# Optimization experiments

Hardware: AMD Instinct MI355X
Metric: run time of the kernel (lower is better)

The kernel has to match this reference:

```python
"""One inference step of two layers of a conditioned hybrid autoregressive decoder.

Layer 0 (even): gated DeltaNet heads (mixer A) and dilated sliding-window softmax
heads (mixer B) side by side: one combined input projection whose columns are
partitioned among all head groups, one output projection over the concatenated
head outputs. Layer 1 (odd): short gated convolution mixer (mixer C).
Every layer is wrapped by a macaron pair of half-step SwiGLU FFNs. Every sub-layer
is pre-RMSNorm followed by adaLN (shift, scale, gate) from a per-sequence
conditioning vector; plain residual adds; one final RMSNorm. NoPE.

Inputs
  x_prompt (BATCH, SEQ, D_MODEL), x_sample (DEC_BATCH, DEC_SEQ, D_MODEL)
  c_prompt (BATCH, D_MODEL), c_sample (DEC_BATCH, D_MODEL)
  state_gdn_S       (N_EVEN, DEC_BATCH, A_HEADS, A_DK, A_DV)  delta-rule matrix state
  state_gdn_conv    (N_EVEN, DEC_BATCH, A_CONV-1, 3*A_WIDTH)  last pre-conv q/k/v rows
  cache_swa_kv_g{g} (N_EVEN, DEC_BATCH, min(W_g, PAST_LEN), 2, B_HPG, B_HD)  last W_g k/v rows
  state_sconv       (N_ODD, DEC_BATCH, C_CONV-1, C_WIDTH)     last conv-input rows
  followed by the weights.
Output tuple
  (y_prompt (BATCH, SEQ, D_MODEL), y_sample (DEC_BATCH, DEC_SEQ, D_MODEL),
   prompt_gdn_S (N_EVEN, BATCH, A_HEADS, A_DK, A_DV),
   prompt_gdn_conv (N_EVEN, BATCH, A_CONV-1, 3*A_WIDTH),
   prompt_swa_kv_g0..g2 (N_EVEN, BATCH, min(W_g, SEQ), 2, B_HPG, B_HD),
   prompt_sconv (N_ODD, BATCH, C_CONV-1, C_WIDTH),
   sample_gdn_S, sample_gdn_conv, sample_swa_kv_g0..g2, sample_sconv
   (same layouts as the corresponding state inputs, leading dim DEC_BATCH))
"""
import math
import jax, jax.numpy as jnp
from jax import lax

D_MODEL = 2048
BATCH = 2
SEQ = 4096
DEPTH = 2
DEC_BATCH = 8
DEC_SEQ = 4
PAST_LEN = 16384

N_EVEN = (DEPTH + 1) // 2
N_ODD = DEPTH // 2
A_DK = 128
A_DV = 128
A_HEADS = (5 * D_MODEL // 8) // A_DK
A_WIDTH = A_HEADS * A_DK
A_CONV = 4
A_CHUNK = 64
B_CONFIGS = ((128, 1), (512, 4), (2048, 16))
B_NGROUPS = len(B_CONFIGS)
B_HD = 64
B_HPG = (D_MODEL - A_WIDTH) // (B_NGROUPS * B_HD)
B_WIDTH = B_NGROUPS * B_HPG * B_HD
B_QBLOCK = 128
B_SCALE = B_HD ** -0.5
C_WIDTH = D_MODEL
C_CONV = 3
FFN_DIM = 5632
N_MOD = 9
EPS = 1e-6
IN0_DIM = 4 * A_WIDTH + 2 * A_HEADS + 3 * B_WIDTH
MIX0_DIM = A_WIDTH + B_WIDTH


def rms_norm(x, gain):
    xf = x.astype(jnp.float32)
    xf = xf * lax.rsqrt(jnp.mean(xf * xf, axis=-1, keepdims=True) + EPS)
    return xf.astype(x.dtype) * gain


def l2_normalize(x):
    xf = x.astype(jnp.float32)
    return xf * lax.rsqrt(jnp.sum(xf * xf, axis=-1, keepdims=True) + EPS)


def modulate(h, shift, scale):
    return h * (1.0 + scale[:, None, :]) + shift[:, None, :]


def swiglu(h, w_up, w_down):
    g, u = jnp.split(h @ w_up, 2, axis=-1)
    return (jax.nn.silu(g) * u) @ w_down


def causal_dwconv(x, buf, w):
    width = w.shape[0]
    L = x.shape[1]
    xp = jnp.concatenate([buf, x], axis=1)
    y = xp[:, 0:L] * w[0]
    for j in range(1, width):
        y = y + xp[:, j:j + L] * w[j]
    return y, xp[:, L:]


def gated_delta_chunked(q, k, v, g, beta, S0, chunk):
    f32 = jnp.float32
    bsz, L, H, K = q.shape
    V = v.shape[-1]
    n = L // chunk

    def blk(t):
        t = t.astype(f32).reshape((bsz, n, chunk, H) + t.shape[3:])
        return jnp.moveaxis(t, (1, 3), (0, 2))

    qc, kc, vc, gc, bc = blk(q), blk(k), blk(v), blk(g), blk(beta)
    gam = jnp.cumsum(gc, axis=-1)
    idx = jnp.arange(chunk)
    causal = idx[:, None] >= idx[None, :]
    strict = idx[:, None] > idx[None, :]
    diff = gam[..., :, None] - gam[..., None, :]
    decay = jnp.where(causal, jnp.exp(jnp.where(causal, diff, 0.0)), 0.0)
    kk = jnp.einsum('nbhik,nbhjk->nbhij', kc, kc)
    tri = jnp.where(strict, bc[..., :, None] * kk * decay, 0.0) + jnp.eye(chunk, dtype=f32)
    rhs = jnp.concatenate([vc * bc[..., None], kc * (bc * jnp.exp(gam))[..., None]], axis=-1)
    sol = lax.linalg.triangular_solve(tri, rhs, left_side=True, lower=True, unit_diagonal=True)
    u_val, w_key = sol[..., :V], sol[..., V:]
    qk = jnp.einsum('nbhik,nbhjk->nbhij', qc, kc) * decay
    q_dec = qc * jnp.exp(gam)[..., None]
    k_dec = kc * jnp.exp(gam[..., -1:] - gam)[..., None]
    g_tot = jnp.exp(gam[..., -1])

    def step(S, xs):
        u_i, w_i, qk_i, qd_i, kd_i, gt_i = xs
        u = u_i - jnp.einsum('bhck,bhkv->bhcv', w_i, S)
        o = jnp.einsum('bhck,bhkv->bhcv', qd_i, S) + jnp.einsum('bhij,bhjv->bhiv', qk_i, u)
        S = S * gt_i[..., None, None] + jnp.einsum('bhck,bhcv->bhkv', kd_i, u)
        return S, o

    S_fin, o = lax.scan(step, S0.astype(f32), (u_val, w_key, qk, q_dec, k_dec, g_tot))
    o = jnp.moveaxis(o, (0, 2), (1, 3)).reshape(bsz, L, H, V)
    return o, S_fin


def dilated_swa(q, k, v, kv_pasts, pos0):
    bsz, L = q.shape[:2]
    qb = math.gcd(L, B_QBLOCK)
    starts = jnp.arange(0, L, qb)
    outs, lses, new_kv = [], [], []
    for g, (win, dil) in enumerate(B_CONFIGS):
        qg = q[:, :, g]
        kv_new = jnp.stack([k[:, :, g], v[:, :, g]], axis=2)
        kv_past = kv_pasts[g]
        n_past = kv_past.shape[1]
        pad = jnp.zeros((bsz, win - n_past) + kv_new.shape[2:], kv_new.dtype)
        kv_full = jnp.concatenate([pad, kv_past, kv_new], axis=1)
        n_keys = win // dil + 1
        qi = jnp.arange(qb)[:, None]
        mi = jnp.arange(n_keys)[None, :]
        loc = win + qi - dil * mi

        def block(i0):
            kv_blk = lax.dynamic_slice_in_dim(kv_full, i0, win + qb, axis=1)
            kv_sel = kv_blk[:, loc]
            q_blk = lax.dynamic_slice_in_dim(qg, i0, qb, axis=1)
            s = jnp.einsum('bqhd,bqmhd->bhqm', q_blk, kv_sel[:, :, :, 0]).astype(jnp.float32) * B_SCALE
            valid = (pos0 + i0 + qi - dil * mi) >= 0
            s = jnp.where(valid, s, -jnp.inf)
            smax = jnp.max(s, axis=-1, keepdims=True)
            p = jnp.exp(s - smax)
            den = jnp.sum(p, axis=-1, keepdims=True)
            o = jnp.einsum('bhqm,bqmhd->bqhd', (p / den).astype(qg.dtype), kv_sel[:, :, :, 1])
            return o, (smax + jnp.log(den))[..., 0]

        o, lse = lax.map(block, starts)
        outs.append(jnp.moveaxis(o, 0, 1).reshape(bsz, L, B_HPG, B_HD))
        lses.append(jnp.transpose(lse, (1, 0, 3, 2)).reshape(bsz, L, B_HPG))
        keep = n_past if n_past > 0 else min(win, L)
        new_kv.append(jnp.concatenate([kv_past, kv_new], axis=1)[:, -keep:])
    alpha = jax.nn.softmax(jnp.stack(lses, axis=0), axis=0)
    y = jnp.concatenate([outs[g] * alpha[g][..., None].astype(outs[g].dtype) for g in range(B_NGROUPS)], axis=2)
    return y.reshape(bsz, L, B_WIDTH), new_kv


def even_mixer(h, pos0, S0, conv_buf, kv_pasts, w_in, conv_w, a_log, dt_bias, onorm, w_out):
    bsz, L, _ = h.shape
    proj = h @ w_in
    qkv_a, z_a, a_a, b_a, qkv_b = jnp.split(
        proj, [3 * A_WIDTH, 4 * A_WIDTH, 4 * A_WIDTH + A_HEADS, 4 * A_WIDTH + 2 * A_HEADS], axis=-1)
    qkv_a, new_conv = causal_dwconv(qkv_a, conv_buf, conv_w)
    qkv_a = jax.nn.silu(qkv_a).reshape(bsz, L, 3, A_HEADS, A_DK)
    q_a = l2_normalize(qkv_a[:, :, 0]) * (A_DK ** -0.5)
    k_a = l2_normalize(qkv_a[:, :, 1])
    v_a = qkv_a[:, :, 2]
    beta = jax.nn.sigmoid(b_a.astype(jnp.float32))
    g_log = -jnp.exp(a_log.astype(jnp.float32)) * jax.nn.softplus(a_a.astype(jnp.float32) + dt_bias.astype(jnp.float32))
    o_a, S_new = gated_delta_chunked(q_a, k_a, v_a, g_log, beta, S0, math.gcd(L, A_CHUNK))
    o_a = rms_norm(o_a.astype(h.dtype), onorm) * jax.nn.silu(z_a.reshape(bsz, L, A_HEADS, A_DV))
    qkv_b = qkv_b.reshape(bsz, L, 3, B_NGROUPS, B_HPG, B_HD)
    o_b, new_kv = dilated_swa(qkv_b[:, :, 0], qkv_b[:, :, 1], qkv_b[:, :, 2], kv_pasts, pos0)
    mix = jnp.concatenate([o_a.reshape(bsz, L, A_WIDTH), o_b], axis=-1) @ w_out
    return mix, S_new.astype(S0.dtype), new_conv, new_kv


def short_conv_mixer(h, conv_buf, w_in, conv_w, w_out):
    bg, cg, xt = jnp.split(h @ w_in, 3, axis=-1)
    y, new_buf = causal_dwconv(cg * xt, conv_buf, conv_w)
    return (bg * y) @ w_out, new_buf


def trunk(x, c, pos0, st_S, st_conv, st_kv, st_sc, p):
    new_S, new_conv, new_sc = [], [], []
    new_kv = [[] for _ in range(B_NGROUPS)]
    for l in range(DEPTH):
        mod = jax.nn.silu(c) @ p['ada_w'][l] + p['ada_b'][l]
        sh1, sc1, g1, sh2, sc2, g2, sh3, sc3, g3 = jnp.split(mod, N_MOD, axis=-1)
        h = modulate(rms_norm(x, p['ln_ffn1'][l]), sh1, sc1)
        x = x + 0.5 * g1[:, None, :] * swiglu(h, p['ffn_w_up'][l, 0], p['ffn_w_down'][l, 0])
        h = modulate(rms_norm(x, p['ln_mix'][l]), sh2, sc2)
        if l % 2 == 0:
            e = l // 2
            mix, S_e, conv_e, kv_e = even_mixer(
                h, pos0, st_S[e], st_conv[e], [kv[e] for kv in st_kv],
                p['w_in0'][e], p['gdn_conv_w'][e], p['gdn_a_log'][e], p['gdn_dt_bias'][e],
                p['gdn_onorm'][e], p['w_out0'][e])
            new_S.append(S_e)
            new_conv.append(conv_e)
            for gi in range(B_NGROUPS):
                new_kv[gi].append(kv_e[gi])
        else:
            o = l // 2
            mix, sc_o = short_conv_mixer(h, st_sc[o], p['sc_w_in'][o], p['sc_conv_w'][o], p['sc_w_out'][o])
            new_sc.append(sc_o)
        x = x + g2[:, None, :] * mix
        h = modulate(rms_norm(x, p['ln_ffn2'][l]), sh3, sc3)
        x = x + 0.5 * g3[:, None, :] * swiglu(h, p['ffn_w_up'][l, 1], p['ffn_w_down'][l, 1])
    y = rms_norm(x, p['ln_final'])
    return (y, jnp.stack(new_S), jnp.stack(new_conv), jnp.stack(new_kv[0]), jnp.stack(new_kv[1]),
            jnp.stack(new_kv[2]), jnp.stack(new_sc))


def setup_inputs(seed: int = 0) -> dict:
    key = jax.random.key(seed)
    ks = iter(jax.random.split(key, 40))
    f32 = jnp.float32

    def nrm(shape, scale):
        return jax.random.normal(next(ks), shape, f32) * scale

    D = D_MODEL
    dt = jnp.exp(jax.random.uniform(next(ks), (N_EVEN, A_HEADS), f32, math.log(1e-3), math.log(1e-1)))
    return {
        'x_prompt': nrm((BATCH, SEQ, D), 1.0),
        'x_sample': nrm((DEC_BATCH, DEC_SEQ, D), 1.0),
        'c_prompt': nrm((BATCH, D), 1.0),
        'c_sample': nrm((DEC_BATCH, D), 1.0),
        'state_gdn_S': nrm((N_EVEN, DEC_BATCH, A_HEADS, A_DK, A_DV), 0.5),
        'state_gdn_conv': nrm((N_EVEN, DEC_BATCH, A_CONV - 1, 3 * A_WIDTH), 1.0),
        'cache_swa_kv_g0': nrm((N_EVEN, DEC_BATCH, min(B_CONFIGS[0][0], PAST_LEN), 2, B_HPG, B_HD), 1.0),
        'cache_swa_kv_g1': nrm((N_EVEN, DEC_BATCH, min(B_CONFIGS[1][0], PAST_LEN), 2, B_HPG, B_HD), 1.0),
        'cache_swa_kv_g2': nrm((N_EVEN, DEC_BATCH, min(B_CONFIGS[2][0], PAST_LEN), 2, B_HPG, B_HD), 1.0),
        'state_sconv': nrm((N_ODD, DEC_BATCH, C_CONV - 1, C_WIDTH), 1.0),
        'ada_w': nrm((DEPTH, D, N_MOD * D), D ** -0.5),
        'ada_b': nrm((DEPTH, N_MOD * D), 0.02),
        'ln_ffn1': 1.0 + nrm((DEPTH, D), 0.05),
        'ln_mix': 1.0 + nrm((DEPTH, D), 0.05),
        'ln_ffn2': 1.0 + nrm((DEPTH, D), 0.05),
        'ln_final': 1.0 + nrm((D,), 0.05),
        'ffn_w_up': nrm((DEPTH, 2, D, 2 * FFN_DIM), D ** -0.5),
        'ffn_w_down': nrm((DEPTH, 2, FFN_DIM, D), FFN_DIM ** -0.5),
        'w_in0': nrm((N_EVEN, D, IN0_DIM), D ** -0.5),
        'gdn_conv_w': nrm((N_EVEN, A_CONV, 3 * A_WIDTH), A_CONV ** -0.5),
        'gdn_a_log': jnp.log(jax.random.uniform(next(ks), (N_EVEN, A_HEADS), f32, 1.0, 16.0)),
        'gdn_dt_bias': dt + jnp.log(-jnp.expm1(-dt)),
        'gdn_onorm': 1.0 + nrm((N_EVEN, A_DV), 0.05),
        'w_out0': nrm((N_EVEN, MIX0_DIM, D), MIX0_DIM ** -0.5),
        'sc_w_in': nrm((N_ODD, D, 3 * C_WIDTH), D ** -0.5),
        'sc_conv_w': nrm((N_ODD, C_CONV, C_WIDTH), C_CONV ** -0.5),
        'sc_w_out': nrm((N_ODD, C_WIDTH, D), C_WIDTH ** -0.5),
    }


def reference(x_prompt, x_sample, c_prompt, c_sample, state_gdn_S, state_gdn_conv,
              cache_swa_kv_g0, cache_swa_kv_g1, cache_swa_kv_g2, state_sconv,
              ada_w, ada_b, ln_ffn1, ln_mix, ln_ffn2, ln_final, ffn_w_up, ffn_w_down,
              w_in0, gdn_conv_w, gdn_a_log, gdn_dt_bias, gdn_onorm, w_out0,
              sc_w_in, sc_conv_w, sc_w_out):
    params = {
        'ada_w': ada_w, 'ada_b': ada_b, 'ln_ffn1': ln_ffn1, 'ln_mix': ln_mix,
        'ln_ffn2': ln_ffn2, 'ln_final': ln_final, 'ffn_w_up': ffn_w_up, 'ffn_w_down': ffn_w_down,
        'w_in0': w_in0, 'gdn_conv_w': gdn_conv_w, 'gdn_a_log': gdn_a_log,
        'gdn_dt_bias': gdn_dt_bias, 'gdn_onorm': gdn_onorm, 'w_out0': w_out0,
        'sc_w_in': sc_w_in, 'sc_conv_w': sc_conv_w, 'sc_w_out': sc_w_out,
    }
    dt = x_prompt.dtype
    bp = x_prompt.shape[0]
    p_S0 = jnp.zeros((N_EVEN, bp, A_HEADS, A_DK, A_DV), dt)
    p_conv0 = jnp.zeros((N_EVEN, bp, A_CONV - 1, 3 * A_WIDTH), dt)
    p_kv0 = [jnp.zeros((N_EVEN, bp, 0, 2, B_HPG, B_HD), dt) for _ in range(B_NGROUPS)]
    p_sc0 = jnp.zeros((N_ODD, bp, C_CONV - 1, C_WIDTH), dt)
    (y_prompt, p_S, p_conv, p_kv_g0, p_kv_g1, p_kv_g2, p_sc) = trunk(
        x_prompt, c_prompt, 0, p_S0, p_conv0, p_kv0, p_sc0, params)
    (y_sample, s_S, s_conv, s_kv_g0, s_kv_g1, s_kv_g2, s_sc) = trunk(
        x_sample, c_sample, PAST_LEN, state_gdn_S, state_gdn_conv,
        [cache_swa_kv_g0, cache_swa_kv_g1, cache_swa_kv_g2], state_sconv, params)
    return (y_prompt, y_sample, p_S, p_conv, p_kv_g0, p_kv_g1, p_kv_g2, p_sc,
            s_S, s_conv, s_kv_g0, s_kv_g1, s_kv_g2, s_sc)
```

## Files before the change

### kernel.hip

```cpp
#include <hip/hip_runtime.h>
#include <cstdio>
#include <cstdint>

#ifndef MK_N_LAUNCHES
#define MK_N_LAUNCHES 1
#endif

namespace pg8 {
#define PG8_LAS __attribute__((address_space(3)))
typedef unsigned short bf16_t;
typedef short bf16x8 __attribute__((ext_vector_type(8)));
typedef float f32x4 __attribute__((ext_vector_type(4)));
typedef unsigned u32x4 __attribute__((ext_vector_type(4)));
constexpr int BM = 256, BK = 64, HALF = 128, HTB = HALF * BK * 2, STAGE_BYTES = 8 * HTB, NXCD = 8, WGM = 8;

__host__ __device__ __forceinline__ int lds_byte(int r, int c) { const int st = (r >> 4) * 2 + (c >> 5), rr = r & 15, cc = c & 31, ob = rr * 64 + cc * 2; return st * 1024 + (ob ^ (((ob >> 9) & 1) << 5)); }
__host__ __device__ __forceinline__ void stage_rc(int b, int& R, int& C) { const int st = b / 1024, sb = b % 1024, swz = sb ^ (((sb >> 9) & 1) << 5); R = (st >> 1) * 16 + swz / 64; C = (st & 1) * 32 + (swz % 64) / 2; }
__host__ __device__ __forceinline__ int perm32(int rho) { const int n = rho >> 4, i = rho & 15; return 8 * (i >> 2) + 4 * n + (i & 3); }

struct Unit { int pm, pn; };
struct Gemm { const bf16_t* A; const bf16_t* Bt; int M, N, K; };

struct StaticOrder {
    int nM, nN, nwg, G, c;
    __host__ __device__ void init(int M, int N, int G_, int c_) { nM = M / BM; nN = N / BM; nwg = nM * nN; G = G_; c = c_; }
    __host__ __device__ bool next(int i, Unit& u) const {
        const long L = (long)i * G + c; if (L >= nwg) return false;
        int wgid = (int)L; { const int q = nwg / NXCD, r = nwg % NXCD, xcd = wgid % NXCD, off = wgid / NXCD; wgid = (xcd < r ? xcd * (q + 1) : r * (q + 1) + (xcd - r) * q) + off; }
        const int nig = WGM * nN, gid = wgid / nig, fm = gid * WGM, gsz = (nM - fm) < WGM ? (nM - fm) : WGM;
        u.pm = fm + ((wgid % nig) % gsz); u.pn = (wgid % nig) / gsz; return true;
    }
    __device__ __forceinline__ void a_ready(const Unit&) const {}
    __device__ __forceinline__ void done(const Unit&) const {}
};

__device__ __forceinline__ unsigned cvt_pk_bf16(float lo, float hi) { unsigned r; asm volatile("v_cvt_pk_bf16_f32 %0, %1, %2" : "=v"(r) : "v"(lo), "v"(hi)); return r; }
__device__ __forceinline__ float silu_f(float x) { return x * __builtin_amdgcn_rcpf(1.0f + __expf(-x)); }

constexpr int E_MV = 8224, E_MPROMPT = 8192, E_D = 2048, E_NMOD = 18432;
__device__ __forceinline__ int seq_of_row(int r) { return r < E_MPROMPT ? (r >> 12) : 2 + ((r - E_MPROMPT) >> 2); }

struct EpiSwiglu {
    static constexpr bool PERM = true, AFTER_DRAIN = false;
    bf16_t* O; int ldc;
    __device__ __forceinline__ void operator()(const f32x4 (&acc)[2][2][4][2], const Unit& u, int wr, int wc, int fr, int fq) const {
        const int row0 = u.pm * BM + wr * 64 + fr, col0 = u.pn * HALF + wc * 32 + 8 * fq;
#pragma unroll
        for (int ai = 0; ai < 2; ++ai)
#pragma unroll
            for (int m = 0; m < 4; ++m) { bf16_t* rowp = O + (size_t)(row0 + ai * HALF + m * 16) * ldc + col0;
                const f32x4 g0 = acc[ai][0][m][0], g1 = acc[ai][0][m][1], u0 = acc[ai][1][m][0], u1 = acc[ai][1][m][1];
                u32x4 w; w.x = cvt_pk_bf16(silu_f(g0[0]) * u0[0], silu_f(g0[1]) * u0[1]); w.y = cvt_pk_bf16(silu_f(g0[2]) * u0[2], silu_f(g0[3]) * u0[3]);
                w.z = cvt_pk_bf16(silu_f(g1[0]) * u1[0], silu_f(g1[1]) * u1[1]); w.w = cvt_pk_bf16(silu_f(g1[2]) * u1[2], silu_f(g1[3]) * u1[3]);
                *(u32x4*)rowp = w; }
    }
};
struct EpiResid {
    static constexpr bool PERM = false, AFTER_DRAIN = false;
    float* X; const float* gate; float scale;
    __device__ __forceinline__ void operator()(const f32x4 (&acc)[2][2][4][2], const Unit& u, int wr, int wc, int fr, int fq) const {
        const int col0 = u.pn * BM + wc * 32 + 4 * fq;
#pragma unroll
        for (int ai = 0; ai < 2; ++ai)
#pragma unroll
            for (int m = 0; m < 4; ++m) { const int r = u.pm * BM + ai * HALF + wr * 64 + m * 16 + fr;
                if (r < E_MV) { const float* gp = gate + (size_t)seq_of_row(r) * E_NMOD + col0; float* xp = X + (size_t)r * E_D + col0;
#pragma unroll
                    for (int bj = 0; bj < 2; ++bj)
#pragma unroll
                        for (int n = 0; n < 2; ++n) { const f32x4 gv = *(const f32x4*)(gp + bj * HALF + n * 16); f32x4 xv = *(const f32x4*)(xp + bj * HALF + n * 16);
                            xv = xv + (gv * scale) * acc[ai][bj][m][n]; *(f32x4*)(xp + bj * HALF + n * 16) = xv; } }
                if (m & 1) asm volatile("" ::: "memory"); }
    }
};
struct EpiIn0 {
    static constexpr bool PERM = true, AFTER_DRAIN = false;
    bf16_t* O; int ldc; float* AB;
    __device__ __forceinline__ void operator()(const f32x4 (&acc)[2][2][4][2], const Unit& u, int wr, int wc, int fr, int fq) const {
        const int row0 = u.pm * BM + wr * 64 + fr;
        if (u.pn < 29) { const int col0 = u.pn * BM + wc * 32 + 8 * fq;
#pragma unroll
            for (int ai = 0; ai < 2; ++ai)
#pragma unroll
                for (int m = 0; m < 4; ++m) { bf16_t* rowp = O + (size_t)(row0 + ai * HALF + m * 16) * ldc + col0;
#pragma unroll
                    for (int bj = 0; bj < 2; ++bj) { const f32x4 v0 = acc[ai][bj][m][0], v1 = acc[ai][bj][m][1];
                        u32x4 w; w.x = cvt_pk_bf16(v0[0], v0[1]); w.y = cvt_pk_bf16(v0[2], v0[3]); w.z = cvt_pk_bf16(v1[0], v1[1]); w.w = cvt_pk_bf16(v1[2], v1[3]);
                        *(u32x4*)(rowp + bj * HALF) = w; } }
        } else if (wc == 0) {
#pragma unroll
            for (int ai = 0; ai < 2; ++ai)
#pragma unroll
                for (int m = 0; m < 4; ++m) { float* rowp = AB + (size_t)(row0 + ai * HALF + m * 16) * 32 + 8 * fq;
                    *(f32x4*)rowp = acc[ai][0][m][0]; *(f32x4*)(rowp + 4) = acc[ai][0][m][1]; }
        }
    }
};
struct EpiIn1 {
    static constexpr bool PERM = true, AFTER_DRAIN = false;
    bf16_t* BG; bf16_t* P;
    __device__ __forceinline__ void operator()(const f32x4 (&acc)[2][2][4][2], const Unit& u, int wr, int wc, int fr, int fq) const {
        const int row0 = u.pm * BM + wr * 64 + fr;
        if (u.pn < 8) { const int col0 = u.pn * BM + wc * 32 + 8 * fq;
#pragma unroll
            for (int ai = 0; ai < 2; ++ai)
#pragma unroll
                for (int m = 0; m < 4; ++m) { bf16_t* rowp = BG + (size_t)(row0 + ai * HALF + m * 16) * E_D + col0;
#pragma unroll
                    for (int bj = 0; bj < 2; ++bj) { const f32x4 v0 = acc[ai][bj][m][0], v1 = acc[ai][bj][m][1];
                        u32x4 w; w.x = cvt_pk_bf16(v0[0], v0[1]); w.y = cvt_pk_bf16(v0[2], v0[3]); w.z = cvt_pk_bf16(v1[0], v1[1]); w.w = cvt_pk_bf16(v1[2], v1[3]);
                        *(u32x4*)(rowp + bj * HALF) = w; } }
        } else { const int col0 = (u.pn - 8) * HALF + wc * 32 + 8 * fq;
#pragma unroll
            for (int ai = 0; ai < 2; ++ai)
#pragma unroll
                for (int m = 0; m < 4; ++m) { bf16_t* rowp = P + (size_t)(row0 + ai * HALF + m * 16) * E_D + col0;
                    const f32x4 a0 = acc[ai][0][m][0], a1 = acc[ai][0][m][1], b0 = acc[ai][1][m][0], b1 = acc[ai][1][m][1];
                    u32x4 w; w.x = cvt_pk_bf16(a0[0] * b0[0], a0[1] * b0[1]); w.y = cvt_pk_bf16(a0[2] * b0[2], a0[3] * b0[3]);
                    w.z = cvt_pk_bf16(a1[0] * b1[0], a1[1] * b1[1]); w.w = cvt_pk_bf16(a1[2] * b1[2], a1[3] * b1[3]);
                    *(u32x4*)rowp = w; }
        }
    }
};

template <class Epi, class Sched, bool ALIGN_EPI = false, bool SP2 = false>
__device__ __forceinline__ void gemm_phase(PG8_LAS unsigned char* lds, const Gemm g, const Sched& S, const Epi& E) {
    const int tid = threadIdx.x, wid = __builtin_amdgcn_readfirstlane(tid >> 6), lane = tid & 63, wr = wid >> 2, wc = wid & 3, fr = lane & 15, fq = lane >> 4;
    const int K = g.K, nt = K / BK;
    unsigned voffA[2], voffB[2];
#pragma unroll
    for (int i = 0; i < 2; ++i) { int R, C; stage_rc(tid * 16 + i * 8192, R, C); const int Rb = Epi::PERM ? ((R & ~31) + perm32(R & 31)) : R;
        voffA[i] = (unsigned)(R * K + C) * 2u; voffB[i] = (unsigned)(Rb * K + C) * 2u; }
    const size_t kstep = (size_t)(BK * 2);
    const size_t hstep = (size_t)HALF * K * 2;
    const size_t tstep = 2 * hstep;
    const unsigned ldsw = (unsigned)wid * 1024u;
    const int aoff = lds_byte(wr * 64 + fr, fq * 8), boff = lds_byte(wc * 32 + fr, fq * 8);
#define PG8_SA(b, h) (((b) * 2 + (h)) * HTB)
#define PG8_SB(b, h) ((4 + (b) * 2 + (h)) * HTB)
#define PG8_STAGE(bufoff, gbase, voff) do { _Pragma("unroll") for (int _i = 0; _i < 2; ++_i) \
        __builtin_amdgcn_global_load_lds((const unsigned*)((const char*)(gbase) + (voff)[_i]), (PG8_LAS unsigned*)(lds + (bufoff) + ldsw + _i * 8192), 16, 0, 0); } while (0)
#define PG8_LDA(dst, b, h) do { _Pragma("unroll") for (int m = 0; m < 4; ++m) _Pragma("unroll") for (int k = 0; k < 2; ++k) dst[m][k] = *(const PG8_LAS bf16x8*)(lds + PG8_SA(b, h) + aoff + m * 2048 + k * 1024); } while (0)
#define PG8_LDB(dst, b, h) do { _Pragma("unroll") for (int n = 0; n < 2; ++n) _Pragma("unroll") for (int k = 0; k < 2; ++k) dst[n][k] = *(const PG8_LAS bf16x8*)(lds + PG8_SB(b, h) + boff + n * 2048 + k * 1024); } while (0)
#define PG8_MMA(ai, bj, At, Bt) do { __builtin_amdgcn_s_setprio(1); _Pragma("unroll") for (int m = 0; m < 4; ++m) _Pragma("unroll") for (int n = 0; n < 2; ++n) _Pragma("unroll") for (int k = 0; k < 2; ++k) \
        acc[ai][bj][m][n] = __builtin_amdgcn_mfma_f32_16x16x32_bf16(Bt[n][k], At[m][k], acc[ai][bj][m][n], 0, 0, 0); __builtin_amdgcn_s_setprio(0); } while (0)
#define PG8_WAIT_V(n) asm volatile("s_waitcnt vmcnt(" #n ")" ::: "memory")
#define PG8_WAIT_L(n) asm volatile("s_waitcnt lgkmcnt(" #n ")" ::: "memory")
#define PG8_BAR __builtin_amdgcn_s_barrier()
#define PG8_SCHED __builtin_amdgcn_sched_barrier(0)
    Unit cur, nxt; int ui = 0;
    if (!S.next(0, cur)) return;
    f32x4 acc[2][2][4][2];
#pragma unroll
    for (int a = 0; a < 2; ++a)
#pragma unroll
        for (int b = 0; b < 2; ++b)
#pragma unroll
            for (int m = 0; m < 4; ++m)
#pragma unroll
                for (int n = 0; n < 2; ++n) acc[a][b][m][n] = (f32x4){0.f, 0.f, 0.f, 0.f};
    bf16x8 At[4][2], B0[2][2], B1[2][2];
    const char* cA = (const char*)g.A + (size_t)cur.pm * tstep; const char* cB = (const char*)g.Bt + (size_t)cur.pn * tstep;
    S.a_ready(cur);
    if constexpr (SP2) {
        PG8_STAGE(PG8_SB(0, 0), cB, voffB); PG8_STAGE(PG8_SB(0, 1), cB + hstep, voffB); PG8_STAGE(PG8_SA(0, 0), cA, voffA); PG8_STAGE(PG8_SA(0, 1), cA + hstep, voffA);
        if (wr == 1) PG8_BAR;
        PG8_WAIT_V(2); PG8_BAR;
        PG8_STAGE(PG8_SB(1, 0), cB + kstep, voffB); PG8_STAGE(PG8_SA(1, 0), cA + kstep, voffA); PG8_STAGE(PG8_SB(1, 1), cB + hstep + kstep, voffB);
        PG8_WAIT_V(6); PG8_BAR;
    } else {
        PG8_STAGE(PG8_SB(0, 0), cB, voffB); PG8_STAGE(PG8_SA(0, 0), cA, voffA); PG8_STAGE(PG8_SB(0, 1), cB + hstep, voffB); PG8_STAGE(PG8_SA(0, 1), cA + hstep, voffA);
        if (wr == 1) PG8_BAR;
        PG8_WAIT_V(4); PG8_BAR;
        PG8_STAGE(PG8_SB(1, 0), cB + kstep, voffB); PG8_STAGE(PG8_SA(1, 0), cA + kstep, voffA); PG8_STAGE(PG8_SB(1, 1), cB + hstep + kstep, voffB);
        PG8_WAIT_V(6); PG8_BAR;
    }
    for (;;) {
        const bool has_next = S.next(ui + 1, nxt);
        const char* nA = has_next ? (const char*)g.A + (size_t)nxt.pm * tstep : cA; const char* nB = has_next ? (const char*)g.Bt + (size_t)nxt.pn * tstep : cB;
        for (int t = 0; t < nt; t += 2) {
            const bool last = (t == nt - 2);
            const char* a1 = cA + (size_t)(t + 1) * kstep;
            const char* a2 = last ? nA : cA + (size_t)(t + 2) * kstep; const char* b2 = last ? nB : cB + (size_t)(t + 2) * kstep;
            const char* a3 = a2 + kstep; const char* b3 = b2 + kstep;
            if (last && has_next) S.a_ready(nxt);
            if constexpr (SP2) {
            PG8_LDB(B0, 0, 0); PG8_LDB(B1, 0, 1); PG8_SCHED; PG8_LDA(At, 0, 0); PG8_STAGE(PG8_SA(1, 1), a1 + hstep, voffA);
            PG8_WAIT_V(8); PG8_WAIT_L(0); PG8_BAR; PG8_MMA(0, 0, At, B0); PG8_MMA(0, 1, At, B1); PG8_BAR; PG8_SCHED;
            PG8_LDA(At, 0, 1); PG8_STAGE(PG8_SB(0, 0), b2, voffB); PG8_STAGE(PG8_SB(0, 1), b2 + hstep, voffB); PG8_STAGE(PG8_SA(0, 0), a2, voffA);
            PG8_WAIT_V(8); PG8_WAIT_L(0); PG8_BAR; PG8_MMA(1, 0, At, B0); PG8_MMA(1, 1, At, B1); PG8_BAR; PG8_SCHED;
            PG8_LDB(B0, 1, 0); PG8_LDB(B1, 1, 1); PG8_SCHED; PG8_LDA(At, 1, 0); PG8_STAGE(PG8_SA(0, 1), a2 + hstep, voffA);
            PG8_WAIT_V(8); PG8_WAIT_L(0); PG8_BAR; PG8_MMA(0, 0, At, B0); PG8_MMA(0, 1, At, B1); PG8_BAR; PG8_SCHED;
            PG8_LDA(At, 1, 1); PG8_STAGE(PG8_SB(1, 0), b3, voffB); PG8_STAGE(PG8_SB(1, 1), b3 + hstep, voffB); PG8_STAGE(PG8_SA(1, 0), a3, voffA);
            PG8_WAIT_V(8); PG8_WAIT_L(0); PG8_BAR; PG8_MMA(1, 0, At, B0); PG8_MMA(1, 1, At, B1); PG8_BAR; PG8_SCHED;
            } else {
            PG8_LDB(B0, 0, 0); PG8_SCHED; PG8_LDA(At, 0, 0); PG8_STAGE(PG8_SA(1, 1), a1 + hstep, voffA);
            PG8_WAIT_L(8); PG8_BAR; PG8_WAIT_L(0); PG8_MMA(0, 0, At, B0); PG8_BAR; PG8_SCHED;
            PG8_LDB(B1, 0, 1); PG8_STAGE(PG8_SB(0, 0), b2, voffB);
            PG8_BAR; PG8_WAIT_L(0); PG8_MMA(0, 1, At, B1); PG8_BAR;
            PG8_LDA(At, 0, 1); PG8_STAGE(PG8_SA(0, 0), a2, voffA);
            PG8_BAR; PG8_WAIT_L(0); PG8_MMA(1, 0, At, B0); PG8_BAR; PG8_SCHED;
            PG8_STAGE(PG8_SB(0, 1), b2 + hstep, voffB);
            PG8_WAIT_V(6); PG8_BAR; PG8_MMA(1, 1, At, B1); PG8_BAR;
            PG8_LDB(B0, 1, 0); PG8_SCHED; PG8_LDA(At, 1, 0); PG8_STAGE(PG8_SA(0, 1), a2 + hstep, voffA);
            PG8_WAIT_L(8); PG8_BAR; PG8_WAIT_L(0); PG8_MMA(0, 0, At, B0); PG8_BAR; PG8_SCHED;
            PG8_LDB(B1, 1, 1); PG8_STAGE(PG8_SB(1, 0), b3, voffB);
            PG8_BAR; PG8_WAIT_L(0); PG8_MMA(0, 1, At, B1); PG8_BAR;
            PG8_LDA(At, 1, 1); PG8_STAGE(PG8_SA(1, 0), a3, voffA);
            PG8_BAR; PG8_WAIT_L(0); PG8_MMA(1, 0, At, B0); PG8_BAR; PG8_SCHED;
            PG8_STAGE(PG8_SB(1, 1), b3 + hstep, voffB);
            PG8_WAIT_V(6); PG8_BAR; PG8_MMA(1, 1, At, B1); PG8_BAR;
            }
        }
        if constexpr (ALIGN_EPI) { if (wr == 0) PG8_BAR; }
        if constexpr (!Epi::AFTER_DRAIN) { E(acc, cur, wr, wc, fr, fq); S.done(cur); }
        if (!has_next) break;
#pragma unroll
        for (int a = 0; a < 2; ++a)
#pragma unroll
            for (int b = 0; b < 2; ++b)
#pragma unroll
                for (int m = 0; m < 4; ++m)
#pragma unroll
                    for (int n = 0; n < 2; ++n) acc[a][b][m][n] = (f32x4){0.f, 0.f, 0.f, 0.f};
        cur = nxt; cA = nA; cB = nB; ++ui;
        if constexpr (ALIGN_EPI) { if (wr == 1) PG8_BAR; }
    }
    PG8_WAIT_V(0);
    if constexpr (!ALIGN_EPI) { if (wr == 0) PG8_BAR; }
    PG8_BAR;
#undef PG8_SA
#undef PG8_SB
#undef PG8_STAGE
#undef PG8_LDA
#undef PG8_LDB
#undef PG8_MMA
#undef PG8_WAIT_V
#undef PG8_WAIT_L
#undef PG8_BAR
#undef PG8_SCHED
}
}

constexpr int NWAVES = 8;
constexpr int D = 2048, SEQ = 4096, NBP = 2, NBS = 8, LSMP = 4;
constexpr int MPROMPT = NBP * SEQ;
constexpr int MV = MPROMPT + NBS * LSMP;
constexpr int MP = 8448;
constexpr int FF = 5632, NUP = 2 * FF;
constexpr int AW = 1280, AH = 10, ADK = 128;
constexpr int BW = 768, NGRP = 3, HPG = 4, HD = 64;
constexpr int IN0 = 7444, IN0P = 7680, PLD = 7424;
constexpr int QB_OFF = 5120;
constexpr int IN1 = 6144;
constexpr int NSEQ = 10, NMOD = 9 * D;
constexpr int PASTLEN = 16384;
constexpr float EPS = 1e-6f;
constexpr float B_SCALE = 0.125f;
__host__ __device__ __forceinline__ int swaW(int g) { return 128 << (2 * g); }
__host__ __device__ __forceinline__ int swaD(int g) { return 1 << (2 * g); }

constexpr size_t O_YP = 0, O_YS = O_YP + (size_t)MPROMPT * D, O_PS = O_YS + (size_t)NBS * LSMP * D, O_PCONV = O_PS + (size_t)NBP * AH * 128 * 128,
    O_PKV0 = O_PCONV + (size_t)NBP * 3 * 3840, O_PKV1 = O_PKV0 + (size_t)NBP * 128 * 512, O_PKV2 = O_PKV1 + (size_t)NBP * 512 * 512, O_PSC = O_PKV2 + (size_t)NBP * 2048 * 512,
    O_SS = O_PSC + (size_t)NBP * 2 * D, O_SCONV = O_SS + (size_t)NBS * AH * 128 * 128, O_SKV0 = O_SCONV + (size_t)NBS * 3 * 3840, O_SKV1 = O_SKV0 + (size_t)NBS * 128 * 512,
    O_SKV2 = O_SKV1 + (size_t)NBS * 512 * 512, O_SSC = O_SKV2 + (size_t)NBS * 2048 * 512, O_END = O_SSC + (size_t)NBS * 2 * D;
static_assert(O_END == 32399872, "output size");

constexpr size_t MiB = 1u << 20;
constexpr size_t WS_CTL = 0, CTL_ZERO_BYTES = 1 * MiB;
constexpr size_t WS_MOD = 1 * MiB;
constexpr size_t WS_G = 3 * MiB;
constexpr size_t WS_BETA = 4 * MiB;
constexpr size_t WS_LSE = 5 * MiB;
constexpr size_t WS_AB = 6 * MiB;
constexpr size_t WS_WUP = 8 * MiB;
constexpr size_t WUP_STRIDE = (size_t)NUP * D * 2;
constexpr size_t WS_WDN = WS_WUP + 4 * WUP_STRIDE;
constexpr size_t WDN_STRIDE = (size_t)D * FF * 2;
constexpr size_t WS_WIN0 = WS_WDN + 4 * WDN_STRIDE;
constexpr size_t WS_WOUT0 = WS_WIN0 + (size_t)IN0P * D * 2;
constexpr size_t WS_WIN1 = WS_WOUT0 + (size_t)D * D * 2;
constexpr size_t WS_WOUT1 = WS_WIN1 + (size_t)IN1 * D * 2;
constexpr size_t WS_X = WS_WOUT1 + (size_t)D * D * 2;
constexpr size_t WS_H = WS_X + (size_t)MP * D * 4;
constexpr size_t WS_ACT = WS_H + (size_t)MP * D * 2;
constexpr size_t WS_PROJ = WS_ACT + (size_t)MP * FF * 2;
constexpr size_t WS_MIX = WS_PROJ + (size_t)MP * PLD * 2;
constexpr size_t WS_QKVC = WS_MIX + (size_t)MP * D * 2;
constexpr size_t WS_OA = WS_QKVC + (size_t)MP * 3840 * 2;
constexpr size_t WS_OB = WS_OA + (size_t)MP * AW * 4;
constexpr size_t WS_GT = WS_OB + (size_t)MP * BW * 4;
constexpr size_t WS_CHK = WS_GT + 8192;
constexpr size_t CHK_STRIDE = 90112, CHK_WN = 32768, CHK_QD = 49152, CHK_QK = 65536, CHK_KD = 73728;
constexpr int N_CHUNK_UNITS = NBP * AH * (SEQ / 64);
constexpr size_t WS_END = WS_CHK + (size_t)N_CHUNK_UNITS * CHK_STRIDE;
static_assert(WS_MOD + (size_t)2 * NSEQ * NMOD * 4 <= WS_G && WS_AB + (size_t)MP * 32 * 4 <= WS_WUP, "small buffers");
static_assert(WS_WUP % 256 == 0 && WS_X % 256 == 0 && WS_H % 256 == 0 && WS_ACT % 256 == 0 && WS_PROJ % 256 == 0 && WS_MIX % 256 == 0 && WS_QKVC % 256 == 0 && WS_OA % 256 == 0 && WS_OB % 256 == 0 && WS_CHK % 256 == 0, "alignment");

constexpr int CW_TMO = 0, CW_CODE = 1;
constexpr int CW_BAR = 4096;

constexpr int RING_OFF = 0, RING_BYTES = 131072;
constexpr int LDSCTL_OFF = RING_BYTES, MISC_OFF = LDSCTL_OFF + 320;
constexpr int LDS_BYTES = 147456;
constexpr int SM_OFF = RING_BYTES + 1024, SM_WAVE = 1536;
static_assert(MISC_OFF + 128 <= LDS_BYTES, "LDS map");

#define GAS __attribute__((address_space(1)))
#define LAS __attribute__((address_space(3)))
typedef unsigned short bf16;
typedef unsigned v4u __attribute__((ext_vector_type(4)));
typedef unsigned v2u __attribute__((ext_vector_type(2)));
typedef float f32x4 __attribute__((ext_vector_type(4)));
typedef float f32x2 __attribute__((ext_vector_type(2)));
typedef GAS unsigned gu32;
typedef float f32x16 __attribute__((ext_vector_type(16)));
typedef short bf16x8s __attribute__((ext_vector_type(8)));
#define RLX_AGENT __ATOMIC_RELAXED, __HIP_MEMORY_SCOPE_AGENT
#define LDS_WAIT() asm volatile("s_waitcnt lgkmcnt(0)" ::: "memory")
#define VM_WAIT() asm volatile("s_waitcnt vmcnt(0)" ::: "memory")
__device__ __forceinline__ unsigned f2bf(float f) { unsigned u = __builtin_bit_cast(unsigned, f); return (u + 0x7fffu + ((u >> 16) & 1u)) >> 16; }
__device__ __forceinline__ unsigned pk2(float lo, float hi) { return f2bf(lo) | (f2bf(hi) << 16); }
__device__ __forceinline__ float bf_lo(unsigned w) { return __builtin_bit_cast(float, w << 16); }
__device__ __forceinline__ float bf_hi(unsigned w) { return __builtin_bit_cast(float, w & 0xffff0000u); }
__device__ __forceinline__ float bf2f(bf16 h) { return __builtin_bit_cast(float, (unsigned)h << 16); }

#define XB_TMO      128
#define XB_XCNT(j)  (256  + 64 * (j))
#define XB_XSUB(j)  (1280 + 64 * (j))
#define XB_XGEN(j)  (2304 + 64 * (j))
#define XB_TOP      3328
#define XB_TOPGEN   3392
#define XCD_BAR_WORDS 3456
#define XB_SPIN_CAP (1u << 18)

__device__ __forceinline__ unsigned xb_ld(unsigned* p)              { return __hip_atomic_load(p, __ATOMIC_RELAXED, __HIP_MEMORY_SCOPE_AGENT); }
__device__ __forceinline__ unsigned xb_add(unsigned* p, unsigned v) { return __hip_atomic_fetch_add(p, v, __ATOMIC_RELAXED, __HIP_MEMORY_SCOPE_AGENT); }
__device__ __forceinline__ unsigned xb_xcc_id() { return (unsigned)__builtin_amdgcn_s_getreg((3 << 11) | 20) & 0xFu; }
#define XB_SPIN(cond, bar) do { unsigned _sp = 0; while (cond) { __builtin_amdgcn_s_sleep(1); \
    if ((++_sp & 255u) == 0u) { if (xb_ld(&(bar)[XB_TMO])) break; if (_sp > XB_SPIN_CAP) { atomicAdd(&(bar)[XB_TMO], 1u); break; } } } } while (0)

struct XcdBarrier {
    unsigned* bar; unsigned x;
    volatile LAS unsigned* st;
};
__device__ __forceinline__ XcdBarrier xcd_barrier_post(unsigned* bar, volatile LAS unsigned* st) {
    XcdBarrier b; b.bar = bar; b.x = xb_xcc_id(); b.st = st;
    if (threadIdx.x == 0) (void)xb_add(&bar[XB_XCNT(b.x)], 1u);
    return b;
}
__device__ __forceinline__ void xcd_barrier_complete(unsigned* bar, unsigned x, unsigned& nloc, unsigned& nx) {
    const unsigned G = gridDim.x * gridDim.y * gridDim.z;
    unsigned sum, cnt, mine, sp = 0u;
    for (;;) {
        sum = 0u; cnt = 0u; mine = 0u;
#pragma unroll
        for (unsigned j = 0; j < 16; ++j) { const unsigned c = xb_ld(&bar[XB_XCNT(j)]); sum += c; cnt += (c > 0u) ? 1u : 0u; mine = (j == x) ? c : mine; }
        if (sum == G) break;
        __builtin_amdgcn_s_sleep(1);
        if ((++sp & 255u) == 0u) { if (xb_ld(&bar[XB_TMO])) break; if (sp > XB_SPIN_CAP) { atomicAdd(&bar[XB_TMO], 1u); break; } }
    }
    nloc = mine > 0u ? mine : 1u; nx = cnt > 0u ? cnt : 1u;
}
__device__ __forceinline__ void xcd_barrier(const XcdBarrier& b) {
    asm volatile("s_waitcnt vmcnt(0)" ::: "memory");
    __syncthreads();
    if (threadIdx.x == 0) {
        unsigned* bar = b.bar;
        __builtin_amdgcn_s_waitcnt(0);
        unsigned nloc = b.st[0], nx = b.st[1];
        if (nloc == 0u) { xcd_barrier_complete(bar, b.x, nloc, nx); b.st[0] = nloc; b.st[1] = nx; }
        const unsigned old = xb_add(&bar[XB_XSUB(b.x)], 1u);
        const unsigned gen = old / nloc;
        if (old + 1u == (gen + 1u) * nloc) {
            __builtin_amdgcn_fence(__ATOMIC_RELEASE, "agent");
            asm volatile("s_waitcnt vmcnt(0)" ::: "memory");
            const unsigned og = xb_add(&bar[XB_TOP], 1u);
            const unsigned tg = og / nx;
            if (og + 1u == (tg + 1u) * nx) xb_add(&bar[XB_TOPGEN], 1u);
            else XB_SPIN(xb_ld(&bar[XB_TOPGEN]) == tg, bar);
            __builtin_amdgcn_fence(__ATOMIC_ACQUIRE, "agent");
            xb_add(&bar[XB_XGEN(b.x)], 1u);
            asm volatile("s_waitcnt vmcnt(0)" ::: "memory");
        } else {
            XB_SPIN(xb_ld(&bar[XB_XGEN(b.x)]) == gen, bar);
            __builtin_amdgcn_fence(__ATOMIC_ACQUIRE, "agent");
            asm volatile("s_waitcnt vmcnt(0)" ::: "memory");
        }
    }
    __syncthreads();
}

struct Args { const float* in[27]; float* out; unsigned char* ws; int ph_lo, ph_hi; };
struct Frame {
    LAS unsigned char* lds;
    volatile LAS unsigned* MISC;
    gu32* ctl;
    int tid, lane, wave;
    int vcu, G;
    float* out;
    unsigned char* ws;
};

__device__ __forceinline__ float wave_sum(float v) {
#pragma unroll
    for (int o = 1; o < 64; o <<= 1) v += __shfl_xor(v, o);
    return v;
}
__device__ __forceinline__ float wave_max(float v) {
#pragma unroll
    for (int o = 1; o < 64; o <<= 1) v = fmaxf(v, __shfl_xor(v, o));
    return v;
}

__device__ __forceinline__ int src_col(int kind, int rr) {
    if (kind == 0) return rr;
    if (kind == 1) { const int t = rr >> 8, cc = rr & 255; return cc < 128 ? t * 128 + cc : FF + t * 128 + (cc - 128); }
    if (kind == 2) { if (rr < 5120) return rr; if (rr < 7424) return rr + 20; if (rr < 7444) return rr - 7424 + 5120; return -1; }
    if (rr < 2048) return rr;
    { const int q = rr - 2048, t = q >> 8, cc = q & 255; return cc < 128 ? 2048 + t * 128 + cc : 4096 + t * 128 + (cc - 128); }
}
__device__ __forceinline__ void p0_transpose_item(const float* W, int K, int N, bf16* WT, int kind, LAS float* scr, int item, int nblk, int lane) {
    const int kb = item / nblk, nb = item % nblk, k0 = 64 * kb, n0 = 32 * nb;
    const int sc = src_col(kind, n0 + (lane & 31));
#pragma unroll 8
    for (int i = 0; i < 32; ++i) { const int kk = 2 * i + (lane >> 5); scr[kk * 33 + (lane & 31)] = sc >= 0 ? W[(size_t)(k0 + kk) * N + sc] : 0.f; }
    LDS_WAIT(); asm volatile("" ::: "memory");
    const int c = lane & 7;
#pragma unroll
    for (int j = 0; j < 4; ++j) { const int n = (lane >> 3) + 8 * j; const LAS float* s = scr + (8 * c) * 33 + n;
        v4u o; o.x = pk2(s[0 * 33], s[1 * 33]); o.y = pk2(s[2 * 33], s[3 * 33]); o.z = pk2(s[4 * 33], s[5 * 33]); o.w = pk2(s[6 * 33], s[7 * 33]);
        *(GAS v4u*)(WT + (size_t)(n0 + n) * K + k0 + 8 * c) = o; }
    LDS_WAIT(); asm volatile("" ::: "memory");
}
__device__ __forceinline__ void p0_weights(Frame& F, const Args& args) {
    LAS float* scr = (LAS float*)(F.lds + RING_OFF + F.wave * 16384);
    const int gw = F.vcu * NWAVES + F.wave, NGW = F.G * NWAVES;
    constexpr int I_UP = (D / 64) * (NUP / 32), I_DN = (FF / 64) * (D / 32), I_IN0 = (D / 64) * (IN0P / 32), I_O = (D / 64) * (D / 32), I_IN1 = (D / 64) * (IN1 / 32);
    constexpr int NITEMS = 4 * I_UP + 4 * I_DN + I_IN0 + I_O + I_IN1 + I_O;
    for (int it = gw; it < NITEMS; it += NGW) {
        int r = it;
        if (r < 4 * I_UP) { const int w = r / I_UP; r -= w * I_UP;
            p0_transpose_item((args.in[16]) + (size_t)w * D * NUP, D, NUP, (bf16*)(F.ws + WS_WUP + w * WUP_STRIDE), 1, scr, r, NUP / 32, F.lane); continue; }
        r -= 4 * I_UP;
        if (r < 4 * I_DN) { const int w = r / I_DN; r -= w * I_DN;
            p0_transpose_item((args.in[17]) + (size_t)w * FF * D, FF, D, (bf16*)(F.ws + WS_WDN + w * WDN_STRIDE), 0, scr, r, D / 32, F.lane); continue; }
        r -= 4 * I_DN;
        if (r < I_IN0) { p0_transpose_item((args.in[18]), D, IN0, (bf16*)(F.ws + WS_WIN0), 2, scr, r, IN0P / 32, F.lane); continue; }
        r -= I_IN0;
        if (r < I_O) { p0_transpose_item((args.in[23]), D, D, (bf16*)(F.ws + WS_WOUT0), 0, scr, r, D / 32, F.lane); continue; }
        r -= I_O;
        if (r < I_IN1) { p0_transpose_item((args.in[24]), D, IN1, (bf16*)(F.ws + WS_WIN1), 3, scr, r, IN1 / 32, F.lane); continue; }
        r -= I_IN1;
        p0_transpose_item((args.in[26]), D, D, (bf16*)(F.ws + WS_WOUT1), 0, scr, r, D / 32, F.lane);
    }
}
__device__ __forceinline__ void p0_mod(Frame& F, const Args& args) {
    LAS float* SC = (LAS float*)(F.lds + RING_OFF);
    LAS float* RED = (LAS float*)(F.lds + RING_OFF + 81920);
    __syncthreads();
    for (int i = F.tid; i < NSEQ * D; i += NWAVES * 64) { const int s = i / D, k = i % D; const float c = s < NBP ? (args.in[2])[s * D + k] : (args.in[3])[(s - NBP) * D + k];
        SC[k * NSEQ + s] = c / (1.0f + __expf(-c)); }
    __syncthreads();
    for (int slab = F.vcu; slab < 256; slab += F.G) {
        const int l = slab >> 7, n0 = (slab & 127) * 144;
        float acc[NSEQ][4];
#pragma unroll
        for (int s = 0; s < NSEQ; ++s) { acc[s][0] = 0.f; acc[s][1] = 0.f; acc[s][2] = 0.f; acc[s][3] = 0.f; }
        if (F.lane < 36) {
            const float* wp = (args.in[10]) + ((size_t)l * D + F.wave * 256) * NMOD + n0 + 4 * F.lane;
            const LAS float* sp = SC + (F.wave * 256) * NSEQ;
#pragma unroll 8
            for (int k = 0; k < 256; ++k) { const f32x4 w = *(const f32x4*)(wp + (size_t)k * NMOD);
#pragma unroll
                for (int s = 0; s < NSEQ; ++s) { const float c = sp[k * NSEQ + s]; acc[s][0] += c * w[0]; acc[s][1] += c * w[1]; acc[s][2] += c * w[2]; acc[s][3] += c * w[3]; } }
#pragma unroll
            for (int s = 0; s < NSEQ; ++s)
#pragma unroll
                for (int j = 0; j < 4; ++j) RED[(F.wave * NSEQ + s) * 144 + 4 * F.lane + j] = acc[s][j];
        }
        __syncthreads();
        for (int i = F.tid; i < NSEQ * 144; i += NWAVES * 64) { const int s = i / 144, j = i % 144; float v = (args.in[11])[l * NMOD + n0 + j];
#pragma unroll
            for (int w = 0; w < 8; ++w) v += RED[(w * NSEQ + s) * 144 + j];
            ((float*)(F.ws + WS_MOD))[((size_t)l * NSEQ + s) * NMOD + n0 + j] = v; }
        __syncthreads();
    }
}

__device__ __forceinline__ void norm_phase(Frame& F, const Args& args, const float* gain, const float* shift, const float* scale, bool first) {
    const int gw = F.vcu * NWAVES + F.wave, NGW = F.G * NWAVES;
    for (int m = gw; m < MP; m += NGW) {
        GAS v4u* o16 = (GAS v4u*)(((bf16*)(F.ws + WS_H)) + (size_t)m * D);
        if (m >= MV) {
#pragma unroll
            for (int j = 0; j < 4; ++j) o16[64 * j + F.lane] = (v4u){0u, 0u, 0u, 0u};
            continue; }
        const float* src = first ? (m < MPROMPT ? (args.in[0]) + (size_t)m * D : (args.in[1]) + (size_t)(m - MPROMPT) * D) : ((float*)(F.ws + WS_X)) + (size_t)m * D;
        const int seq = pg8::seq_of_row(m);
        f32x4 v[4][2]; float ss = 0.f;
#pragma unroll
        for (int j = 0; j < 4; ++j)
#pragma unroll
            for (int h = 0; h < 2; ++h) { v[j][h] = *(const f32x4*)(src + 512 * j + 8 * F.lane + 4 * h); ss += (v[j][h].x * v[j][h].x + v[j][h].y * v[j][h].y) + (v[j][h].z * v[j][h].z + v[j][h].w * v[j][h].w); }
        if (first) {
#pragma unroll
            for (int j = 0; j < 4; ++j)
#pragma unroll
                for (int h = 0; h < 2; ++h) *(f32x4*)(((float*)(F.ws + WS_X)) + (size_t)m * D + 512 * j + 8 * F.lane + 4 * h) = v[j][h]; }
        const float rstd = 1.0f / sqrtf(wave_sum(ss) * (1.0f / D) + EPS);
        const float* shp = shift + (size_t)seq * NMOD; const float* scp = scale + (size_t)seq * NMOD;
#pragma unroll
        for (int j = 0; j < 4; ++j) { float r[8];
#pragma unroll
            for (int h = 0; h < 2; ++h) { const int e = 512 * j + 8 * F.lane + 4 * h; const f32x4 g = *(const f32x4*)(gain + e), sh = *(const f32x4*)(shp + e), sc = *(const f32x4*)(scp + e);
                const f32x4 y = (v[j][h] * rstd) * g * (sc + 1.0f) + sh; r[4 * h + 0] = y.x; r[4 * h + 1] = y.y; r[4 * h + 2] = y.z; r[4 * h + 3] = y.w; }
            v4u o; o.x = pk2(r[0], r[1]); o.y = pk2(r[2], r[3]); o.z = pk2(r[4], r[5]); o.w = pk2(r[6], r[7]);
            o16[64 * j + F.lane] = o; }
    }
}
__device__ __forceinline__ void final_norm_phase(Frame& F, const Args& args) {
    const int gw = F.vcu * NWAVES + F.wave, NGW = F.G * NWAVES;
    for (int m = gw; m < MV; m += NGW) {
        const float* src = ((float*)(F.ws + WS_X)) + (size_t)m * D; float* dst = F.out + O_YP + (size_t)m * D;
        f32x4 v[8]; float ss = 0.f;
#pragma unroll
        for (int j = 0; j < 8; ++j) { v[j] = *(const f32x4*)(src + 256 * j + 4 * F.lane); ss += (v[j].x * v[j].x + v[j].y * v[j].y) + (v[j].z * v[j].z + v[j].w * v[j].w); }
        const float rstd = 1.0f / sqrtf(wave_sum(ss) * (1.0f / D) + EPS);
#pragma unroll
        for (int j = 0; j < 8; ++j) { const f32x4 g = *(const f32x4*)((args.in[15]) + 256 * j + 4 * F.lane); *(f32x4*)(dst + 256 * j + 4 * F.lane) = (v[j] * rstd) * g; }
    }
}

__device__ __forceinline__ float softplus_f(float x) { return x > 20.f ? x : log1pf(__expf(x)); }
__device__ __forceinline__ void gdn_prep(Frame& F, const Args& args) {
    const int gw = F.vcu * NWAVES + F.wave, NGW = F.G * NWAVES;
    for (int id = gw; id < MV * AH; id += NGW) {
        const int m = id / AH, h = id % AH;
        const bool smp = m >= MPROMPT; const int t = smp ? ((m - MPROMPT) & 3) : (m & (SEQ - 1)); const int sb = smp ? ((m - MPROMPT) >> 2) : 0;
        float y[3][2];
#pragma unroll
        for (int part = 0; part < 3; ++part) {
            const int c = part * AW + h * ADK + 2 * F.lane;
            float a0 = 0.f, a1 = 0.f;
#pragma unroll
            for (int j = 0; j < 4; ++j) { const int tt = t - 3 + j; float x0, x1;
                if (tt >= 0) { const unsigned w = *(const unsigned*)(((bf16*)(F.ws + WS_PROJ)) + (size_t)(m - t + tt) * PLD + c); x0 = bf_lo(w); x1 = bf_hi(w); }
                else if (smp) { const f32x2 w = *(const f32x2*)((args.in[5]) + (size_t)(sb * 3 + (3 + tt)) * 3840 + c); x0 = w.x; x1 = w.y; }
                else { x0 = 0.f; x1 = 0.f; }
                const f32x2 cw = *(const f32x2*)((args.in[19]) + (size_t)j * 3840 + c); a0 += cw.x * x0; a1 += cw.y * x1; }
            y[part][0] = a0 / (1.0f + __expf(-a0)); y[part][1] = a1 / (1.0f + __expf(-a1));
        }
        const float sq = wave_sum(y[0][0] * y[0][0] + y[0][1] * y[0][1]), sk = wave_sum(y[1][0] * y[1][0] + y[1][1] * y[1][1]);
        const float rq = (1.0f / sqrtf(sq + EPS)) * 0.08838834764831845f, rk = 1.0f / sqrtf(sk + EPS);
        bf16* qrow = ((bf16*)(F.ws + WS_QKVC)) + (size_t)m * 3840 + h * ADK + 2 * F.lane;
        *(unsigned*)(qrow) = pk2(y[0][0] * rq, y[0][1] * rq); *(unsigned*)(qrow + AW) = pk2(y[1][0] * rk, y[1][1] * rk); *(unsigned*)(qrow + 2 * AW) = pk2(y[2][0], y[2][1]);
        if (F.lane == 0) { const float aa = ((float*)(F.ws + WS_AB))[(size_t)m * 32 + h], bb = ((float*)(F.ws + WS_AB))[(size_t)m * 32 + 10 + h];
            ((float*)(F.ws + WS_G))[(size_t)m * AH + h] = -__expf((args.in[20])[h]) * softplus_f(aa + (args.in[21])[h]); ((float*)(F.ws + WS_BETA))[(size_t)m * AH + h] = 1.0f / (1.0f + __expf(-bb)); }
    }
}
__device__ __forceinline__ void swa_prompt(Frame& F, const Args& args) {
    LAS unsigned* Ks = (LAS unsigned*)(F.lds + RING_OFF);
    LAS unsigned* Vs = (LAS unsigned*)(F.lds + RING_OFF + 25600);
    LAS float* Qs = (LAS float*)(F.lds + RING_OFF + 51200);
    LAS float* Ps = (LAS float*)(F.lds + RING_OFF + 51200 + 16384) + F.wave * 132;
    for (int u = F.vcu; u < 1536; u += F.G) {
        const int b = u / 768, r1 = u % 768, g = r1 >> 8, r2 = r1 & 255, hs = r2 >> 6, rb = r2 & 63;
        const int d = swaD(g), nqb = 64 / d, res = rb / nqb, qb = rb % nqb, s0 = qb * 64;
        const int hcol = (g * HPG + hs) * HD;
        __syncthreads();
        {
            const int ch = F.tid & 7;
#pragma unroll
            for (int p = 0; p < 3; ++p) { const int j = (F.tid >> 3) + 64 * p, s = s0 - 128 + j;
                v4u kv = (v4u){0u, 0u, 0u, 0u}, vv = kv;
                if (s >= 0) { const bf16* rowp = ((bf16*)(F.ws + WS_PROJ)) + (size_t)(b * SEQ + res + d * s) * PLD + QB_OFF + hcol + 8 * ch; kv = *(const v4u*)(rowp + BW); vv = *(const v4u*)(rowp + 2 * BW); }
                LAS unsigned* kd = Ks + j * 33 + 4 * ch; kd[0] = kv.x; kd[1] = kv.y; kd[2] = kv.z; kd[3] = kv.w;
                LAS unsigned* vd = Vs + j * 33 + 4 * ch; vd[0] = vv.x; vd[1] = vv.y; vd[2] = vv.z; vd[3] = vv.w; }
            { const int i = F.tid >> 3; const bf16* rowp = ((bf16*)(F.ws + WS_PROJ)) + (size_t)(b * SEQ + res + d * (s0 + i)) * PLD + QB_OFF + hcol + 8 * ch; const v4u qv = *(const v4u*)rowp;
              LAS float* qd = Qs + i * 64 + 8 * ch;
              qd[0] = bf_lo(qv.x) * B_SCALE; qd[1] = bf_hi(qv.x) * B_SCALE; qd[2] = bf_lo(qv.y) * B_SCALE; qd[3] = bf_hi(qv.y) * B_SCALE;
              qd[4] = bf_lo(qv.z) * B_SCALE; qd[5] = bf_hi(qv.z) * B_SCALE; qd[6] = bf_lo(qv.w) * B_SCALE; qd[7] = bf_hi(qv.w) * B_SCALE; }
        }
        __syncthreads();
        for (int qi = 0; qi < 8; ++qi) {
            const int i = F.wave * 8 + qi;
            const int j1 = i + F.lane, j2 = i + 64 + F.lane, j3 = i + 128;
            float a1 = 0.f, a2 = 0.f;
#pragma unroll 8
            for (int c = 0; c < 32; ++c) { const f32x2 q = *(const LAS f32x2*)(Qs + i * 64 + 2 * c); const unsigned k1 = Ks[j1 * 33 + c], k2 = Ks[j2 * 33 + c];
                a1 += q.x * bf_lo(k1) + q.y * bf_hi(k1); a2 += q.x * bf_lo(k2) + q.y * bf_hi(k2); }
            float a3; { const unsigned k3 = Ks[j3 * 33 + (F.lane >> 1)]; const float kk = (F.lane & 1) ? bf_hi(k3) : bf_lo(k3); a3 = wave_sum(Qs[i * 64 + F.lane] * kk); }
            if (s0 - 128 + j1 < 0) a1 = -INFINITY;
            if (s0 - 128 + j2 < 0) a2 = -INFINITY;
            const float mx = wave_max(fmaxf(fmaxf(a1, a2), a3));
            const float p1 = __expf(a1 - mx), p2 = __expf(a2 - mx), p3 = __expf(a3 - mx);
            const float den = wave_sum(p1 + p2) + p3, rden = 1.0f / den;
            Ps[F.lane] = p1 * rden; Ps[64 + F.lane] = p2 * rden; if (F.lane == 0) Ps[128] = p3 * rden;
            LDS_WAIT(); asm volatile("" ::: "memory");
            float o = 0.f;
            const LAS bf16* vcol = (const LAS bf16*)Vs + F.lane;
#pragma unroll 4
            for (int jj = 0; jj < 129; ++jj) o += Ps[jj] * bf2f(vcol[(i + jj) * 66]);
            const size_t mq = (size_t)(b * SEQ + res + d * (s0 + i));
            ((float*)(F.ws + WS_OB))[mq * BW + hcol + F.lane] = o;
            if (F.lane == 0) ((float*)(F.ws + WS_LSE))[mq * 12 + g * HPG + hs] = mx + __logf(den);
            LDS_WAIT(); asm volatile("" ::: "memory");
        }
    }
    __syncthreads();
}
__device__ __forceinline__ void swa_sample(Frame& F, const Args& args) {
    LAS float* Ps = (LAS float*)(F.lds + RING_OFF + 51200 + 16384) + F.wave * 132;
    const int gw = F.vcu * NWAVES + F.wave, NGW = F.G * NWAVES;
    for (int id = gw; id < NBS * LSMP * 12; id += NGW) {
        const int sb = id / 48, r1 = id % 48, t = r1 / 12, gh = r1 % 12, g = gh >> 2, hs = gh & 3;
        const int d = swaD(g), W = swaW(g);
        const float* cache = g == 0 ? (args.in[6]) : (g == 1 ? (args.in[7]) : (args.in[8]));
        const int hcol = gh * HD;
        const size_t mq = (size_t)(MPROMPT + sb * LSMP + t);
        const bf16* qrow = ((bf16*)(F.ws + WS_PROJ)) + mq * PLD + QB_OFF + hcol;
        float sc[3];
#pragma unroll
        for (int pass = 0; pass < 3; ++pass) {
            const int mm = pass * 64 + F.lane; float a = -INFINITY;
            if (mm <= 128) { const int p = t - d * mm; a = 0.f;
                if (p >= 0) { const bf16* kr = ((bf16*)(F.ws + WS_PROJ)) + (size_t)(MPROMPT + sb * LSMP + p) * PLD + QB_OFF + BW + hcol;
                    for (int e = 0; e < 64; e += 2) { const unsigned kw = *(const unsigned*)(kr + e), qw = *(const unsigned*)(qrow + e); a += bf_lo(qw) * bf_lo(kw) + bf_hi(qw) * bf_hi(kw); } }
                else { const float* kr = cache + ((size_t)(sb * W + (W + p)) * 2 + 0) * 256 + hs * HD;
                    for (int e = 0; e < 64; e += 2) { const f32x2 kw = *(const f32x2*)(kr + e); const unsigned qw = *(const unsigned*)(qrow + e); a += bf_lo(qw) * kw.x + bf_hi(qw) * kw.y; } }
                a *= B_SCALE; }
            sc[pass] = a;
        }
        const float mx = wave_max(fmaxf(fmaxf(sc[0], sc[1]), sc[2]));
        const float p0 = __expf(sc[0] - mx), p1 = __expf(sc[1] - mx), p2 = __expf(sc[2] - mx);
        const float den = wave_sum(p0 + p1 + p2), rden = 1.0f / den;
        Ps[F.lane] = p0 * rden; Ps[64 + F.lane] = p1 * rden; if (F.lane == 0) Ps[128] = p2 * rden;
        LDS_WAIT(); asm volatile("" ::: "memory");
        float o = 0.f;
        for (int mm = 0; mm <= 128; ++mm) { const int p = t - d * mm; float vv;
            if (p >= 0) vv = bf2f(((bf16*)(F.ws + WS_PROJ))[(size_t)(MPROMPT + sb * LSMP + p) * PLD + QB_OFF + 2 * BW + hcol + F.lane]);
            else vv = cache[((size_t)(sb * W + (W + p)) * 2 + 1) * 256 + hs * HD + F.lane];
            o += Ps[mm] * vv; }
        ((float*)(F.ws + WS_OB))[mq * BW + hcol + F.lane] = o;
        if (F.lane == 0) ((float*)(F.ws + WS_LSE))[mq * 12 + gh] = mx + __logf(den);
        LDS_WAIT(); asm volatile("" ::: "memory");
    }
}
__device__ __forceinline__ void mixer0_copies(Frame& F, const Args& args) {
    const long gt = (long)F.vcu * (NWAVES * 64) + F.tid, NGT = (long)F.G * NWAVES * 64;
    for (long i = gt; i < (long)(NBP + NBS) * 3 * 3840; i += NGT) { const int c = (int)(i % 3840), j = (int)((i / 3840) % 3), s = (int)(i / (3 * 3840));
        if (s < NBP) F.out[O_PCONV + (size_t)(s * 3 + j) * 3840 + c] = bf2f(((bf16*)(F.ws + WS_PROJ))[(size_t)(s * SEQ + SEQ - 3 + j) * PLD + c]);
        else { const int sb = s - NBP; F.out[O_SCONV + (size_t)(sb * 3 + j) * 3840 + c] = bf2f(((bf16*)(F.ws + WS_PROJ))[(size_t)(MPROMPT + sb * LSMP + 1 + j) * PLD + c]); } }
#pragma unroll
    for (int g = 0; g < 3; ++g) {
        const int W = g == 0 ? 128 : (g == 1 ? 512 : 2048);
        const size_t op = g == 0 ? O_PKV0 : (g == 1 ? O_PKV1 : O_PKV2), os = g == 0 ? O_SKV0 : (g == 1 ? O_SKV1 : O_SKV2);
        const float* cache = g == 0 ? (args.in[6]) : (g == 1 ? (args.in[7]) : (args.in[8]));
        const long np = (long)NBP * W * 128, ns = (long)NBS * W * 128;
        for (long i = gt; i < np + ns; i += NGT) {
            const bool smp = i >= np; const long q = smp ? i - np : i;
            const int e4 = (int)(q & 15), hs = (int)((q >> 4) & 3), kv = (int)((q >> 6) & 1), j = (int)((q >> 7) % W), s = (int)((q >> 7) / W);
            const int pcol = QB_OFF + (kv + 1) * BW + (g * HPG + hs) * HD + 4 * e4;
            f32x4 v;
            if (!smp) { const v2u w = *(const v2u*)(((bf16*)(F.ws + WS_PROJ)) + (size_t)(s * SEQ + SEQ - W + j) * PLD + pcol); v = (f32x4){bf_lo(w.x), bf_hi(w.x), bf_lo(w.y), bf_hi(w.y)};
                *(f32x4*)(F.out + op + (size_t)q * 4) = v; }
            else { if (j < W - LSMP) v = *(const f32x4*)(cache + (((size_t)(s * W + j + LSMP) * 2 + kv) * 4 + hs) * 64 + 4 * e4);
                else { const v2u w = *(const v2u*)(((bf16*)(F.ws + WS_PROJ)) + (size_t)(MPROMPT + s * LSMP + (j - (W - LSMP))) * PLD + pcol); v = (f32x4){bf_lo(w.x), bf_hi(w.x), bf_lo(w.y), bf_hi(w.y)}; }
                *(f32x4*)(F.out + os + (size_t)q * 4) = v; }
        }
    }
}
__device__ __forceinline__ void gdn_scan_naive(Frame& F, const Args& args) {
    LAS bf16* Kb = (LAS bf16*)(F.lds + RING_OFF);
    LAS bf16* Qb = (LAS bf16*)(F.lds + RING_OFF + 16384);
    LAS bf16* Vb = (LAS bf16*)(F.lds + RING_OFF + 32768);
    LAS float* gb = (LAS float*)(F.lds + RING_OFF + 40960);
    LAS float* bb = gb + 64;
    for (int task = 2 * NBP * AH + (F.G - 1 - F.vcu); task < 200; task += F.G) {
        const int chain = task >> 1, hf = task & 1;
        const bool smp = chain >= NBP * AH;
        const int seq = smp ? NBP + (chain - NBP * AH) / AH : chain / AH, h = smp ? (chain - NBP * AH) % AH : chain % AH;
        const int L = smp ? LSMP : SEQ, m0 = smp ? MPROMPT + (seq - NBP) * LSMP : seq * SEQ;
        const int vc = F.lane & 7, kg = F.lane >> 3, v0 = hf * 64 + F.wave * 8;
        float s[16];
        if (smp) {
#pragma unroll
            for (int i = 0; i < 16; ++i) s[i] = (args.in[4])[(((size_t)(seq - NBP) * AH + h) * 128 + kg * 16 + i) * 128 + v0 + vc];
        } else {
#pragma unroll
            for (int i = 0; i < 16; ++i) s[i] = 0.f;
        }
        for (int t0 = 0; t0 < L; t0 += 64) {
            const int nb = (L - t0) < 64 ? (L - t0) : 64;
            __syncthreads();
            for (int i = F.tid; i < nb * 16; i += NWAVES * 64) { const int tt = i >> 4, ch = i & 15; const bf16* rowp = ((bf16*)(F.ws + WS_QKVC)) + (size_t)(m0 + t0 + tt) * 3840 + h * ADK + 8 * ch;
                *(LAS v4u*)(Qb + tt * 128 + 8 * ch) = *(const v4u*)rowp; *(LAS v4u*)(Kb + tt * 128 + 8 * ch) = *(const v4u*)(rowp + AW);
                if (ch < 8) *(LAS v4u*)(Vb + tt * 64 + 8 * ch) = *(const v4u*)(rowp + 2 * AW + hf * 64); }
            if (F.tid < nb) { gb[F.tid] = __expf(((float*)(F.ws + WS_G))[(size_t)(m0 + t0 + F.tid) * AH + h]); bb[F.tid] = ((float*)(F.ws + WS_BETA))[(size_t)(m0 + t0 + F.tid) * AH + h]; }
            __syncthreads();
            for (int tt = 0; tt < nb; ++tt) {
                const float a = gb[tt], be = bb[tt];
                const v4u k0 = *(const LAS v4u*)(Kb + tt * 128 + kg * 16), k1 = *(const LAS v4u*)(Kb + tt * 128 + kg * 16 + 8);
                const v4u q0 = *(const LAS v4u*)(Qb + tt * 128 + kg * 16), q1 = *(const LAS v4u*)(Qb + tt * 128 + kg * 16 + 8);
                const float vv = bf2f(Vb[tt * 64 + F.wave * 8 + vc]);
                float kf[16], qf[16];
                kf[0] = bf_lo(k0.x); kf[1] = bf_hi(k0.x); kf[2] = bf_lo(k0.y); kf[3] = bf_hi(k0.y); kf[4] = bf_lo(k0.z); kf[5] = bf_hi(k0.z); kf[6] = bf_lo(k0.w); kf[7] = bf_hi(k0.w);
                kf[8] = bf_lo(k1.x); kf[9] = bf_hi(k1.x); kf[10] = bf_lo(k1.y); kf[11] = bf_hi(k1.y); kf[12] = bf_lo(k1.z); kf[13] = bf_hi(k1.z); kf[14] = bf_lo(k1.w); kf[15] = bf_hi(k1.w);
                qf[0] = bf_lo(q0.x); qf[1] = bf_hi(q0.x); qf[2] = bf_lo(q0.y); qf[3] = bf_hi(q0.y); qf[4] = bf_lo(q0.z); qf[5] = bf_hi(q0.z); qf[6] = bf_lo(q0.w); qf[7] = bf_hi(q0.w);
                qf[8] = bf_lo(q1.x); qf[9] = bf_hi(q1.x); qf[10] = bf_lo(q1.y); qf[11] = bf_hi(q1.y); qf[12] = bf_lo(q1.z); qf[13] = bf_hi(q1.z); qf[14] = bf_lo(q1.w); qf[15] = bf_hi(q1.w);
                float part = 0.f;
#pragma unroll
                for (int i = 0; i < 16; ++i) { s[i] *= a; part += kf[i] * s[i]; }
                part += __shfl_xor(part, 8); part += __shfl_xor(part, 16); part += __shfl_xor(part, 32);
                const float dl = be * (vv - part);
                float op = 0.f;
#pragma unroll
                for (int i = 0; i < 16; ++i) { s[i] += kf[i] * dl; op += qf[i] * s[i]; }
                op += __shfl_xor(op, 8); op += __shfl_xor(op, 16); op += __shfl_xor(op, 32);
                if (kg == 0) ((float*)(F.ws + WS_OA))[(size_t)(m0 + t0 + tt) * AW + h * ADK + v0 + vc] = op;
            }
        }
        float* so = F.out + (smp ? O_SS + ((size_t)(seq - NBP) * AH + h) * 16384 : O_PS + ((size_t)seq * AH + h) * 16384);
#pragma unroll
        for (int i = 0; i < 16; ++i) so[(size_t)(kg * 16 + i) * 128 + v0 + vc] = s[i];
    }
    __syncthreads();
}

__device__ __forceinline__ unsigned cvtpk(float lo, float hi) { unsigned r; asm("v_cvt_pk_bf16_f32 %0, %1, %2" : "=v"(r) : "v"(lo), "v"(hi)); return r; }
__device__ __forceinline__ int pos4(int k4) { const int g = (k4 >> 2) & 3; return (k4 & ~15) + 4 * (((g & 1) << 1) | (g >> 1)); }
__device__ __forceinline__ bf16x8s pack8(const float (&x)[8]) { v4u w; w.x = cvtpk(x[0], x[1]); w.y = cvtpk(x[2], x[3]); w.z = cvtpk(x[4], x[5]); w.w = cvtpk(x[6], x[7]); return __builtin_bit_cast(bf16x8s, w); }
#define MFMA32(a, b, c) __builtin_amdgcn_mfma_f32_32x32x16_bf16((a), (b), (c), 0, 0, 0)

__device__ __forceinline__ void gdn_chunk_prep(Frame& F, const Args& args) {
    const int gw = F.vcu * NWAVES + F.wave, NGW = F.G * NWAVES;
    LAS float* ALDS = (LAS float*)(F.lds + RING_OFF + F.wave * 16384);
    LAS bf16* TL = (LAS bf16*)ALDS;
    LAS float* GAM = (LAS float*)(F.lds + SM_OFF + F.wave * SM_WAVE);
    LAS float* BET = GAM + 64;
    LAS float* EG = GAM + 128;
    LAS float* EGB = GAM + 192;
    LAS float* KDS = GAM + 256;
    const bf16* QKVC = (const bf16*)(F.ws + WS_QKVC);
    for (int u = gw; u < N_CHUNK_UNITS; u += NGW) {
        int l = F.lane; asm volatile("" : "+v"(l));
        const int r = l & 31, hh = l >> 5;
        const int chain = u >> 6, n = u & 63, b = chain / AH, h = chain % AH, mbase = b * SEQ + 64 * n;
        unsigned char* cb = F.ws + WS_CHK + (size_t)u * CHK_STRIDE;
        {
            const float gl = ((const float*)(F.ws + WS_G))[(size_t)(mbase + l) * AH + h], bl = ((const float*)(F.ws + WS_BETA))[(size_t)(mbase + l) * AH + h];
            float gam = gl;
#pragma unroll
            for (int off = 1; off < 64; off <<= 1) { const float t = __shfl_up(gam, off); if (l >= off) gam += t; }
            const float glast = __shfl(gam, 63);
            const float eg = __expf(gam);
            GAM[l] = gam; BET[l] = bl; EG[l] = eg; EGB[l] = bl * eg; KDS[l] = __expf(glast - gam);
            if (l == 63) ((float*)(F.ws + WS_GT))[u] = eg;
        }
        LDS_WAIT(); asm volatile("" ::: "memory");
        const bf16* qp = QKVC + (size_t)(mbase + r) * 3840 + h * ADK + 8 * hh;
        f32x16 KK00, KK10, KK11, KQ00, KQ01, KQ11;
#pragma unroll
        for (int i = 0; i < 16; ++i) { KK00[i] = 0.f; KK10[i] = 0.f; KK11[i] = 0.f; KQ00[i] = 0.f; KQ01[i] = 0.f; KQ11[i] = 0.f; }
#pragma unroll 2
        for (int s = 0; s < 8; ++s) {
            const bf16x8s kf0 = *(const bf16x8s*)(qp + AW + 16 * s), kf1 = *(const bf16x8s*)(qp + AW + 32 * 3840 + 16 * s);
            const bf16x8s qf0 = *(const bf16x8s*)(qp + 16 * s), qf1 = *(const bf16x8s*)(qp + 32 * 3840 + 16 * s);
            KK00 = MFMA32(kf0, kf0, KK00); KK10 = MFMA32(kf1, kf0, KK10); KK11 = MFMA32(kf1, kf1, KK11);
            KQ00 = MFMA32(kf0, qf0, KQ00); KQ01 = MFMA32(kf0, qf1, KQ01); KQ11 = MFMA32(kf1, qf1, KQ11);
        }
#define GDN_A_TILE(acc, mt, nt) do { const int col = 32 * (nt) + r; const float gamc = GAM[col]; \
            _Pragma("unroll") for (int i4 = 0; i4 < 4; ++i4) { const int rb = 32 * (mt) + 8 * i4 + 4 * hh; const f32x4 gr = *(const LAS f32x4*)(GAM + rb), br = *(const LAS f32x4*)(BET + rb); \
                _Pragma("unroll") for (int e = 0; e < 4; ++e) { const int row = rb + e; ALDS[row * 64 + col] = row > col ? br[e] * acc[4 * i4 + e] * __expf(gr[e] - gamc) : 0.f; } } } while (0)
        GDN_A_TILE(KK00, 0, 0); GDN_A_TILE(KK10, 1, 0); GDN_A_TILE(KK11, 1, 1);
#undef GDN_A_TILE
        {
            bf16* QK = (bf16*)(cb + CHK_QK);
#define GDN_QK_TILE(acc, jt, it, zero) do { const int i_ = 32 * (it) + r; const float gami = GAM[i_]; \
            _Pragma("unroll") for (int i4 = 0; i4 < 4; ++i4) { const int j4 = 32 * (jt) + 8 * i4 + 4 * hh; const f32x4 gj = *(const LAS f32x4*)(GAM + j4); float x[4]; \
                _Pragma("unroll") for (int e = 0; e < 4; ++e) x[e] = (!(zero) && i_ >= j4 + e) ? acc[4 * i4 + e] * __expf(gami - gj[e]) : 0.f; \
                v2u w; w.x = cvtpk(x[0], x[1]); w.y = cvtpk(x[2], x[3]); *(v2u*)(QK + (size_t)i_ * 64 + pos4(j4)) = w; } } while (0)
            GDN_QK_TILE(KQ00, 0, 0, false); GDN_QK_TILE(KQ01, 0, 1, false); GDN_QK_TILE(KQ11, 1, 1, false); GDN_QK_TILE(KQ00, 1, 0, true);
#undef GDN_QK_TILE
        }
        LDS_WAIT(); asm volatile("" ::: "memory");
        float t[64];
#pragma unroll
        for (int i = 0; i < 64; ++i) {
            float s0 = 0.f, s1 = 0.f;
#pragma unroll
            for (int jq = 0; jq < (i + 3) / 4; ++jq) { const f32x4 a = *(const LAS f32x4*)(ALDS + i * 64 + 4 * jq);
#pragma unroll
                for (int e = 0; e < 4; ++e) if (4 * jq + e < i) { if (jq & 1) s1 += a[e] * t[4 * jq + e]; else s0 += a[e] * t[4 * jq + e]; } }
            t[i] = (l == i ? 1.f : 0.f) - (s0 + s1);
        }
        asm volatile("" ::: "memory");
        {
            const int pc = pos4(l & ~3) + (l & 3);
#pragma unroll
            for (int i = 0; i < 64; i += 2) { const unsigned w = cvtpk(t[i], t[i + 1]); TL[i * 72 + pc] = (bf16)(w & 0xffffu); TL[(i + 1) * 72 + pc] = (bf16)(w >> 16); }
        }
        LDS_WAIT(); asm volatile("" ::: "memory");
#define GDN_TFRAG(mt, S4) (*(const LAS bf16x8s*)(TL + (32 * (mt) + r) * 72 + 16 * (S4) + 8 * hh))
        bf16x8s idf[2];
#pragma unroll
        for (int s = 0; s < 2; ++s) { v4u w;
            w.x = (16 * s + 8 * hh + 0 == r ? 0x3F80u : 0u) | (16 * s + 8 * hh + 1 == r ? 0x3F800000u : 0u); w.y = (16 * s + 8 * hh + 2 == r ? 0x3F80u : 0u) | (16 * s + 8 * hh + 3 == r ? 0x3F800000u : 0u);
            w.z = (16 * s + 8 * hh + 4 == r ? 0x3F80u : 0u) | (16 * s + 8 * hh + 5 == r ? 0x3F800000u : 0u); w.w = (16 * s + 8 * hh + 6 == r ? 0x3F80u : 0u) | (16 * s + 8 * hh + 7 == r ? 0x3F800000u : 0u);
            idf[s] = __builtin_bit_cast(bf16x8s, w); }
#pragma unroll 1
        for (int vs = 0; vs < 4; ++vs) {
            bf16x8s bfr[2][2];
#pragma unroll
            for (int tt = 0; tt < 2; ++tt) {
                f32x16 X;
#pragma unroll
                for (int i = 0; i < 16; ++i) X[i] = 0.f;
#pragma unroll
                for (int s = 0; s < 2; ++s) X = MFMA32(*(const bf16x8s*)(qp + 2 * AW + (size_t)tt * 32 * 3840 + 32 * vs + 16 * s), idf[s], X);
#pragma unroll
                for (int s = 0; s < 2; ++s) { const f32x4 b0 = *(const LAS f32x4*)(BET + 32 * tt + 16 * s + 4 * hh), b1 = *(const LAS f32x4*)(BET + 32 * tt + 16 * s + 8 + 4 * hh);
                    const float x[8] = {X[8 * s + 0] * b0[0], X[8 * s + 1] * b0[1], X[8 * s + 2] * b0[2], X[8 * s + 3] * b0[3], X[8 * s + 4] * b1[0], X[8 * s + 5] * b1[1], X[8 * s + 6] * b1[2], X[8 * s + 7] * b1[3]};
                    bfr[tt][s] = pack8(x); }
            }
#pragma unroll
            for (int mt = 0; mt < 2; ++mt) {
                f32x16 U;
#pragma unroll
                for (int i = 0; i < 16; ++i) U[i] = 0.f;
#pragma unroll
                for (int S4 = 0; S4 < 4; ++S4) U = MFMA32(GDN_TFRAG(mt, S4), bfr[S4 >> 1][S4 & 1], U);
#pragma unroll
                for (int q = 0; q < 4; ++q) *(f32x4*)(cb + ((size_t)((vs * 2 + mt) * 4 + q) * 64 + l) * 16) = (f32x4){U[4 * q], U[4 * q + 1], U[4 * q + 2], U[4 * q + 3]};
            }
        }
#pragma unroll 1
        for (int kt = 0; kt < 4; ++kt) {
            bf16x8s afr[2][2];
            bf16* KD = (bf16*)(cb + CHK_KD); bf16* WN = (bf16*)(cb + CHK_WN);
#pragma unroll
            for (int tt = 0; tt < 2; ++tt) {
                f32x16 X;
#pragma unroll
                for (int i = 0; i < 16; ++i) X[i] = 0.f;
#pragma unroll
                for (int s = 0; s < 2; ++s) X = MFMA32(*(const bf16x8s*)(qp + AW + (size_t)tt * 32 * 3840 + 32 * kt + 16 * s), idf[s], X);
#pragma unroll
                for (int i4 = 0; i4 < 4; ++i4) { const int j4 = 32 * tt + 8 * i4 + 4 * hh; const f32x4 kd = *(const LAS f32x4*)(KDS + j4);
                    v2u w; w.x = cvtpk(X[4 * i4] * kd[0], X[4 * i4 + 1] * kd[1]); w.y = cvtpk(X[4 * i4 + 2] * kd[2], X[4 * i4 + 3] * kd[3]);
                    *(v2u*)(KD + (size_t)(32 * kt + r) * 64 + pos4(j4)) = w; }
#pragma unroll
                for (int s = 0; s < 2; ++s) { const f32x4 b0 = *(const LAS f32x4*)(EGB + 32 * tt + 16 * s + 4 * hh), b1 = *(const LAS f32x4*)(EGB + 32 * tt + 16 * s + 8 + 4 * hh);
                    const float x[8] = {X[8 * s + 0] * b0[0], X[8 * s + 1] * b0[1], X[8 * s + 2] * b0[2], X[8 * s + 3] * b0[3], X[8 * s + 4] * b1[0], X[8 * s + 5] * b1[1], X[8 * s + 6] * b1[2], X[8 * s + 7] * b1[3]};
                    afr[tt][s] = pack8(x); }
            }
#pragma unroll
            for (int it = 0; it < 2; ++it) {
                f32x16 WT;
#pragma unroll
                for (int i = 0; i < 16; ++i) WT[i] = 0.f;
#pragma unroll
                for (int S4 = 0; S4 < 4; ++S4) WT = MFMA32(afr[S4 >> 1][S4 & 1], GDN_TFRAG(it, S4), WT);
#pragma unroll
                for (int i4 = 0; i4 < 4; ++i4) { const int k4 = 32 * kt + 8 * i4 + 4 * hh;
                    v2u w; w.x = cvtpk(-WT[4 * i4], -WT[4 * i4 + 1]); w.y = cvtpk(-WT[4 * i4 + 2], -WT[4 * i4 + 3]);
                    *(v2u*)(WN + (size_t)(32 * it + r) * 128 + pos4(k4)) = w; }
            }
        }
#undef GDN_TFRAG
        {
            bf16* QD = (bf16*)(cb + CHK_QD); const int chn = l & 15;
#pragma unroll 4
            for (int itr = 0; itr < 16; ++itr) { const int i = 4 * itr + (l >> 4); const float eg = EG[i];
                const v4u qv = *(const v4u*)(QKVC + (size_t)(mbase + i) * 3840 + h * ADK + 8 * chn);
                v2u lo, hi; lo.x = cvtpk(bf_lo(qv.x) * eg, bf_hi(qv.x) * eg); lo.y = cvtpk(bf_lo(qv.y) * eg, bf_hi(qv.y) * eg); hi.x = cvtpk(bf_lo(qv.z) * eg, bf_hi(qv.z) * eg); hi.y = cvtpk(bf_lo(qv.w) * eg, bf_hi(qv.w) * eg);
                bf16* dst = QD + (size_t)i * 128 + 16 * (chn >> 1) + ((chn & 1) ? 4 : 0);
                *(v2u*)dst = lo; *(v2u*)(dst + 8) = hi; }
        }
        LDS_WAIT(); asm volatile("" ::: "memory");
    }
}

__device__ __forceinline__ void gdn_chunk_scan(Frame& F, const Args& args) {
    if (F.wave != 0) return;
    const int l = F.lane, r = l & 31, hh = l >> 5;
    for (int task = F.vcu; task < NBP * AH * 4; task += F.G) {
        const int chain = task >> 2, vs = task & 3, b = chain / AH, h = chain % AH;
        const unsigned char* cb0 = F.ws + WS_CHK + (size_t)chain * 64 * CHK_STRIDE;
        const float gtv = ((const float*)(F.ws + WS_GT))[chain * 64 + l];
        const unsigned offU = (unsigned)((vs * 8) * 64 + l) * 16u;
        const unsigned offW = (unsigned)CHK_WN + (unsigned)(r * 128 + 8 * hh) * 2u;
        const unsigned offQ = (unsigned)CHK_QD + (unsigned)(r * 128 + 8 * hh) * 2u;
        const unsigned offK = (unsigned)CHK_QK + (unsigned)(r * 64 + 8 * hh) * 2u;
        const unsigned offD = (unsigned)CHK_KD + (unsigned)(r * 64 + 8 * hh) * 2u;
#define GDN_DMA(src, slot, bufb) __builtin_amdgcn_global_load_lds((const unsigned*)(src), (LAS unsigned*)(F.lds + RING_OFF + (bufb) * 65536 + (slot) * 1024), 16, 0, 0)
#define GDN_ISSUE(n_, bufb) do { const unsigned char* cbn = cb0 + (size_t)(n_) * CHK_STRIDE; \
            _Pragma("unroll 1") for (int sl = 0; sl < 8; ++sl) GDN_DMA(cbn + offU + sl * 1024, sl, bufb); \
            _Pragma("unroll 1") for (int j = 0; j < 16; ++j) { GDN_DMA(cbn + offW + (j >> 3) * 8192 + (j & 7) * 32, 8 + j, bufb); GDN_DMA(cbn + offQ + (j >> 3) * 8192 + (j & 7) * 32, 24 + j, bufb); } \
            _Pragma("unroll 1") for (int j = 0; j < 8; ++j) GDN_DMA(cbn + offK + (j >> 2) * 4096 + (j & 3) * 32, 40 + j, bufb); \
            _Pragma("unroll 1") for (int j = 0; j < 16; ++j) GDN_DMA(cbn + offD + (j >> 2) * 4096 + (j & 3) * 32, 48 + j, bufb); } while (0)
        f32x16 Sacc[4];
#pragma unroll
        for (int kt = 0; kt < 4; ++kt)
#pragma unroll
            for (int i = 0; i < 16; ++i) Sacc[kt][i] = 0.f;
        GDN_ISSUE(0, 0);
        float* OA = (float*)(F.ws + WS_OA) + (size_t)(b * SEQ) * AW + h * ADK + 32 * vs + r;
#pragma unroll 1
        for (int n = 0; n < 64; ++n) {
            asm volatile("s_waitcnt vmcnt(0)" ::: "memory");
            if (n + 1 < 64) { const int nb_ = (n + 1) & 1; GDN_ISSUE(n + 1, nb_); }
            __builtin_amdgcn_sched_barrier(0);
            const float gt = __builtin_bit_cast(float, __builtin_amdgcn_readlane(__builtin_bit_cast(int, gtv), n));
            const LAS unsigned char* B = F.lds + RING_OFF + (n & 1) * 65536 + l * 16;
#define GDN_SLOT(sl) (*(const LAS bf16x8s*)(B + (sl) * 1024))
            bf16x8s Sb[4][2];
#pragma unroll
            for (int kt = 0; kt < 4; ++kt)
#pragma unroll
                for (int s = 0; s < 2; ++s) { const float x[8] = {Sacc[kt][8 * s], Sacc[kt][8 * s + 1], Sacc[kt][8 * s + 2], Sacc[kt][8 * s + 3], Sacc[kt][8 * s + 4], Sacc[kt][8 * s + 5], Sacc[kt][8 * s + 6], Sacc[kt][8 * s + 7]}; Sb[kt][s] = pack8(x); }
            f32x16 Up[2];
#pragma unroll
            for (int mt = 0; mt < 2; ++mt)
#pragma unroll
                for (int q = 0; q < 4; ++q) { const f32x4 uq = *(const LAS f32x4*)(B + (mt * 4 + q) * 1024); Up[mt][4 * q] = uq[0]; Up[mt][4 * q + 1] = uq[1]; Up[mt][4 * q + 2] = uq[2]; Up[mt][4 * q + 3] = uq[3]; }
#pragma unroll
            for (int S8 = 0; S8 < 8; ++S8)
#pragma unroll
                for (int mt = 0; mt < 2; ++mt) Up[mt] = MFMA32(GDN_SLOT(8 + mt * 8 + S8), Sb[S8 >> 1][S8 & 1], Up[mt]);
            bf16x8s Ub[2][2];
#pragma unroll
            for (int mt = 0; mt < 2; ++mt)
#pragma unroll
                for (int s = 0; s < 2; ++s) { const float x[8] = {Up[mt][8 * s], Up[mt][8 * s + 1], Up[mt][8 * s + 2], Up[mt][8 * s + 3], Up[mt][8 * s + 4], Up[mt][8 * s + 5], Up[mt][8 * s + 6], Up[mt][8 * s + 7]}; Ub[mt][s] = pack8(x); }
            {
                f32x16 O[2];
#pragma unroll
                for (int mt = 0; mt < 2; ++mt)
#pragma unroll
                    for (int i = 0; i < 16; ++i) O[mt][i] = 0.f;
#pragma unroll
                for (int S8 = 0; S8 < 8; ++S8)
#pragma unroll
                    for (int mt = 0; mt < 2; ++mt) O[mt] = MFMA32(GDN_SLOT(24 + mt * 8 + S8), Sb[S8 >> 1][S8 & 1], O[mt]);
#pragma unroll
                for (int S4 = 0; S4 < 4; ++S4)
#pragma unroll
                    for (int mt = 0; mt < 2; ++mt) if (S4 < 2 * (mt + 1)) O[mt] = MFMA32(GDN_SLOT(40 + mt * 4 + S4), Ub[S4 >> 1][S4 & 1], O[mt]);
#pragma unroll
                for (int mt = 0; mt < 2; ++mt)
#pragma unroll
                    for (int i = 0; i < 16; ++i) OA[(size_t)(64 * n + 32 * mt + (i & 3) + 8 * (i >> 2) + 4 * hh) * AW] = O[mt][i];
            }
#pragma unroll
            for (int kt = 0; kt < 4; ++kt)
#pragma unroll
                for (int i = 0; i < 16; ++i) Sacc[kt][i] *= gt;
#pragma unroll
            for (int S4 = 0; S4 < 4; ++S4)
#pragma unroll
                for (int kt = 0; kt < 4; ++kt) Sacc[kt] = MFMA32(GDN_SLOT(48 + kt * 4 + S4), Ub[S4 >> 1][S4 & 1], Sacc[kt]);
#undef GDN_SLOT
        }
        float* so = F.out + O_PS + (size_t)chain * 16384 + 32 * vs + r;
#pragma unroll
        for (int kt = 0; kt < 4; ++kt)
#pragma unroll
            for (int i = 0; i < 16; ++i) so[(size_t)(32 * kt + (i & 3) + 8 * (i >> 2) + 4 * hh) * 128] = Sacc[kt][i];
        asm volatile("s_waitcnt vmcnt(0)" ::: "memory");
#undef GDN_DMA
#undef GDN_ISSUE
    }
}

__device__ __forceinline__ void mixer0_gate(Frame& F, const Args& args) {
    const int gw = F.vcu * NWAVES + F.wave, NGW = F.G * NWAVES;
    const f32x2 on = *(const f32x2*)((args.in[22]) + 2 * F.lane);
    for (int m = gw; m < MV; m += NGW) {
        bf16* mrow = ((bf16*)(F.ws + WS_MIX)) + (size_t)m * D;
#pragma unroll 2
        for (int h = 0; h < AH; ++h) { const f32x2 o = *(const f32x2*)(((float*)(F.ws + WS_OA)) + (size_t)m * AW + h * ADK + 2 * F.lane);
            const float rs = 1.0f / sqrtf(wave_sum(o.x * o.x + o.y * o.y) * (1.0f / 128.0f) + EPS);
            const unsigned zw = *(const unsigned*)(((bf16*)(F.ws + WS_PROJ)) + (size_t)m * PLD + 3840 + h * ADK + 2 * F.lane); const float z0 = bf_lo(zw), z1 = bf_hi(zw);
            *(unsigned*)(mrow + h * ADK + 2 * F.lane) = pk2(o.x * rs * on.x * (z0 / (1.0f + __expf(-z0))), o.y * rs * on.y * (z1 / (1.0f + __expf(-z1)))); }
#pragma unroll
        for (int hs = 0; hs < HPG; ++hs) { const float l0 = ((float*)(F.ws + WS_LSE))[(size_t)m * 12 + hs], l1 = ((float*)(F.ws + WS_LSE))[(size_t)m * 12 + 4 + hs], l2 = ((float*)(F.ws + WS_LSE))[(size_t)m * 12 + 8 + hs];
            const float mx = fmaxf(fmaxf(l0, l1), l2), e0 = __expf(l0 - mx), e1 = __expf(l1 - mx), e2 = __expf(l2 - mx), rs = 1.0f / (e0 + e1 + e2);
            const float al[3] = {e0 * rs, e1 * rs, e2 * rs};
#pragma unroll
            for (int g = 0; g < 3; ++g) { const int col = (g * HPG + hs) * HD + F.lane; mrow[AW + col] = (bf16)f2bf(((float*)(F.ws + WS_OB))[(size_t)m * BW + col] * al[g]); } }
    }
}
__device__ __forceinline__ void mixer1_conv(Frame& F, const Args& args) {
    const bf16* BG = ((bf16*)(F.ws + WS_PROJ)); const bf16* P = ((bf16*)(F.ws + WS_PROJ)) + (size_t)MP * D;
    const long gt = (long)F.vcu * (NWAVES * 64) + F.tid, NGT = (long)F.G * NWAVES * 64;
    for (long i = gt; i < (long)MV * 256; i += NGT) {
        const int m = (int)(i >> 8), c = (int)(i & 255) * 8;
        const bool smp = m >= MPROMPT; const int t = smp ? ((m - MPROMPT) & 3) : (m & (SEQ - 1)); const int sb = smp ? ((m - MPROMPT) >> 2) : 0;
        float y[8];
#pragma unroll
        for (int e = 0; e < 8; ++e) y[e] = 0.f;
#pragma unroll
        for (int j = 0; j < 3; ++j) { const int tt = t - 2 + j; float pv[8];
            if (tt >= 0) { const v4u w = *(const v4u*)(P + (size_t)(m - t + tt) * D + c); pv[0] = bf_lo(w.x); pv[1] = bf_hi(w.x); pv[2] = bf_lo(w.y); pv[3] = bf_hi(w.y); pv[4] = bf_lo(w.z); pv[5] = bf_hi(w.z); pv[6] = bf_lo(w.w); pv[7] = bf_hi(w.w); }
            else if (smp) { const float* sp = (args.in[9]) + (size_t)(sb * 2 + (2 + tt)) * D + c; const f32x4 a = *(const f32x4*)sp, b = *(const f32x4*)(sp + 4);
                pv[0] = a.x; pv[1] = a.y; pv[2] = a.z; pv[3] = a.w; pv[4] = b.x; pv[5] = b.y; pv[6] = b.z; pv[7] = b.w; }
            else {
#pragma unroll
                for (int e = 0; e < 8; ++e) pv[e] = 0.f; }
            const f32x4 w0 = *(const f32x4*)((args.in[25]) + (size_t)j * D + c), w1 = *(const f32x4*)((args.in[25]) + (size_t)j * D + c + 4);
            y[0] += w0.x * pv[0]; y[1] += w0.y * pv[1]; y[2] += w0.z * pv[2]; y[3] += w0.w * pv[3]; y[4] += w1.x * pv[4]; y[5] += w1.y * pv[5]; y[6] += w1.z * pv[6]; y[7] += w1.w * pv[7]; }
        const v4u bw = *(const v4u*)(BG + (size_t)m * D + c);
        v4u o; o.x = pk2(bf_lo(bw.x) * y[0], bf_hi(bw.x) * y[1]); o.y = pk2(bf_lo(bw.y) * y[2], bf_hi(bw.y) * y[3]); o.z = pk2(bf_lo(bw.z) * y[4], bf_hi(bw.z) * y[5]); o.w = pk2(bf_lo(bw.w) * y[6], bf_hi(bw.w) * y[7]);
        *(v4u*)(((bf16*)(F.ws + WS_MIX)) + (size_t)m * D + c) = o;
    }
    for (long i = gt; i < (long)(NBP + NBS) * 2 * D; i += NGT) { const int c = (int)(i % D), j = (int)((i / D) % 2), s = (int)(i / (2 * D));
        if (s < NBP) F.out[O_PSC + (size_t)(s * 2 + j) * D + c] = bf2f(P[(size_t)(s * SEQ + SEQ - 2 + j) * D + c]);
        else { const int sb = s - NBP; F.out[O_SSC + (size_t)(sb * 2 + j) * D + c] = bf2f(P[(size_t)(MPROMPT + sb * LSMP + 2 + j) * D + c]); } }
}


template <int MODE>
__device__ __forceinline__ void skinny_phase(Frame& F, const bf16* Abase, const bf16* Bt, const int K, const int ntasks, const float* gate, const float scale) {
    LAS float* T = (LAS float*)(F.lds + RING_OFF);
    const int r = F.lane & 31, h = F.lane >> 5, kw = K >> 3, nb = kw >> 6;
    unsigned char* ws = F.ws;
    for (int tsk = F.G - 1 - (int)blockIdx.x; tsk < ntasks; tsk += F.G) {
        int row0, row1;
        if (MODE == 0) { row0 = 256 * (tsk >> 2) + 32 * (tsk & 3); row1 = row0 + 128; }
        else if (MODE == 3 && tsk >= 32) { const int j = tsk - 32; row0 = 256 * (8 + (j >> 2)) + 32 * (j & 3); row1 = row0 + 128; }
        else { row0 = 64 * tsk; row1 = row0 + 32; }
        const bf16* w0 = Bt + (size_t)(row0 + r) * K + F.wave * kw + 8 * h;
        const bf16* w1 = Bt + (size_t)(row1 + r) * K + F.wave * kw + 8 * h;
        const bf16* tk = Abase + (size_t)(MPROMPT + r) * K + F.wave * kw + 8 * h;
        f32x16 acc0, acc1;
#pragma unroll
        for (int i = 0; i < 16; ++i) { acc0[i] = 0.f; acc1[i] = 0.f; }
        bf16x8s ca0[4], ca1[4], cb[4];
#pragma unroll
        for (int s4 = 0; s4 < 4; ++s4) { ca0[s4] = *(const bf16x8s*)(w0 + 16 * s4); ca1[s4] = *(const bf16x8s*)(w1 + 16 * s4); cb[s4] = *(const bf16x8s*)(tk + 16 * s4); }
#pragma unroll 1
        for (int bi = 0; bi < nb; ++bi) {
            bf16x8s na0[4], na1[4], nbb[4];
            const int ko = (bi + 1 < nb) ? (bi + 1) * 64 : bi * 64;
#pragma unroll
            for (int s4 = 0; s4 < 4; ++s4) { na0[s4] = *(const bf16x8s*)(w0 + ko + 16 * s4); na1[s4] = *(const bf16x8s*)(w1 + ko + 16 * s4); nbb[s4] = *(const bf16x8s*)(tk + ko + 16 * s4); }
#pragma unroll
            for (int s4 = 0; s4 < 4; ++s4) { acc0 = __builtin_amdgcn_mfma_f32_32x32x16_bf16(ca0[s4], cb[s4], acc0, 0, 0, 0); acc1 = __builtin_amdgcn_mfma_f32_32x32x16_bf16(ca1[s4], cb[s4], acc1, 0, 0, 0); }
#pragma unroll
            for (int s4 = 0; s4 < 4; ++s4) { ca0[s4] = na0[s4]; ca1[s4] = na1[s4]; cb[s4] = nbb[s4]; }
        }
        __syncthreads();
#pragma unroll
        for (int i = 0; i < 16; ++i) { const int n = (i & 3) + 8 * (i >> 2) + 4 * h;
            T[((F.wave * 2 + 0) * 32 + n) * 32 + r] = acc0[i]; T[((F.wave * 2 + 1) * 32 + n) * 32 + r] = acc1[i]; }
        __syncthreads();
        const int tok = F.tid & 31, n0 = 2 * (F.tid >> 5), row = MPROMPT + tok;
        float v[2][2];
#pragma unroll
        for (int t = 0; t < 2; ++t)
#pragma unroll
            for (int e = 0; e < 2; ++e) { float a = 0.f;
#pragma unroll
                for (int w = 0; w < 8; ++w) a += T[((w * 2 + t) * 32 + n0 + e) * 32 + tok];
                v[t][e] = a; }
        if (MODE == 0) { const int ocol = (row0 >> 8) * 128 + (row0 & 127) + n0;
            *(unsigned*)((bf16*)(ws + WS_ACT) + (size_t)row * FF + ocol) = pk2(pg8::silu_f(v[0][0]) * v[1][0], pg8::silu_f(v[0][1]) * v[1][1]); }
        else if (MODE == 1) { const int seq = pg8::seq_of_row(row);
#pragma unroll
            for (int t = 0; t < 2; ++t) { const int col = (t ? row1 : row0) + n0; float* xp = (float*)(ws + WS_X) + (size_t)row * D + col; const float* gp = gate + (size_t)seq * NMOD + col;
                f32x2 xv = *(f32x2*)xp; const f32x2 gv = *(const f32x2*)gp; xv.x += scale * gv.x * v[t][0]; xv.y += scale * gv.y * v[t][1]; *(f32x2*)xp = xv; } }
        else if (MODE == 2) {
            if (row0 < PLD) {
#pragma unroll
                for (int t = 0; t < 2; ++t) *(unsigned*)((bf16*)(ws + WS_PROJ) + (size_t)row * PLD + (t ? row1 : row0) + n0) = pk2(v[t][0], v[t][1]); }
            else { *(f32x2*)((float*)(ws + WS_AB) + (size_t)row * 32 + n0) = (f32x2){v[0][0], v[0][1]}; } }
        else {
            if (row0 < D) {
#pragma unroll
                for (int t = 0; t < 2; ++t) *(unsigned*)((bf16*)(ws + WS_PROJ) + (size_t)row * D + (t ? row1 : row0) + n0) = pk2(v[t][0], v[t][1]); }
            else { const int pcol = ((row0 >> 8) - 8) * 128 + (row0 & 127) + n0;
                *(unsigned*)((bf16*)(ws + WS_PROJ) + (size_t)MP * D + (size_t)row * D + pcol) = pk2(v[0][0] * v[1][0], v[0][1] * v[1][1]); } }
    }
    __syncthreads();
}

#define IN_PH() (lo <= pid && pid < hi)
#define SEAM() do { if (MK_N_LAUNCHES == 1 && lo <= pid && pid + 1 < hi) xcd_barrier(bar); ++pid; } while (0)
template <int L, int SUB>
__device__ __forceinline__ void sublayer(Frame& F, const Args& args, const XcdBarrier& bar, int& pid, const int lo, const int hi) {
    unsigned char* ws = F.ws;
    const float* modl = (const float*)(ws + WS_MOD) + (size_t)L * NSEQ * NMOD;
    if (IN_PH()) { const float* gain = args.in[SUB == 0 ? 12 : (SUB == 1 ? 13 : 14)] + (size_t)L * D;
        norm_phase(F, args, gain, modl + (size_t)(3 * SUB) * D, modl + (size_t)(3 * SUB + 1) * D, L == 0 && SUB == 0); }
    SEAM();
    if constexpr (SUB != 1) {
        constexpr int f = SUB >> 1;
        if (IN_PH()) { pg8::Gemm g{(const pg8::bf16_t*)(ws + WS_H), (const pg8::bf16_t*)(ws + WS_WUP + (size_t)(L * 2 + f) * WUP_STRIDE), MPROMPT, NUP, D}; pg8::StaticOrder S; S.init(MPROMPT, NUP, F.G, (int)blockIdx.x);
            pg8::EpiSwiglu E{(pg8::bf16_t*)(ws + WS_ACT), FF};
            pg8::gemm_phase<pg8::EpiSwiglu, pg8::StaticOrder, true, true>(F.lds + RING_OFF, g, S, E);
            skinny_phase<0>(F, (const bf16*)(ws + WS_H), (const bf16*)(ws + WS_WUP + (size_t)(L * 2 + f) * WUP_STRIDE), D, 176, nullptr, 0.f); }
        SEAM();
        if (IN_PH()) { pg8::Gemm g{(const pg8::bf16_t*)(ws + WS_ACT), (const pg8::bf16_t*)(ws + WS_WDN + (size_t)(L * 2 + f) * WDN_STRIDE), MPROMPT, D, FF}; pg8::StaticOrder S; S.init(MPROMPT, D, F.G, (int)blockIdx.x);
            pg8::EpiResid E{(float*)(ws + WS_X), modl + (size_t)(3 * SUB + 2) * D, 0.5f};
            pg8::gemm_phase<pg8::EpiResid, pg8::StaticOrder, true, true>(F.lds + RING_OFF, g, S, E);
            skinny_phase<1>(F, (const bf16*)(ws + WS_ACT), (const bf16*)(ws + WS_WDN + (size_t)(L * 2 + f) * WDN_STRIDE), FF, 32, modl + (size_t)(3 * SUB + 2) * D, 0.5f); }
        SEAM();
    } else {
        if constexpr (L == 0) {
            if (IN_PH()) { pg8::Gemm g{(const pg8::bf16_t*)(ws + WS_H), (const pg8::bf16_t*)(ws + WS_WIN0), MPROMPT, IN0P, D}; pg8::StaticOrder S; S.init(MPROMPT, IN0P, F.G, (int)blockIdx.x);
                pg8::EpiIn0 E{(pg8::bf16_t*)(ws + WS_PROJ), PLD, (float*)(ws + WS_AB)};
                pg8::gemm_phase<pg8::EpiIn0, pg8::StaticOrder, true, true>(F.lds + RING_OFF, g, S, E);
                skinny_phase<2>(F, (const bf16*)(ws + WS_H), (const bf16*)(ws + WS_WIN0), D, 117, nullptr, 0.f); }
            SEAM();
            if (IN_PH()) { gdn_prep(F, args); swa_prompt(F, args); swa_sample(F, args); mixer0_copies(F, args); }
            SEAM();
            if (IN_PH()) { gdn_chunk_prep(F, args); }
            SEAM();
            if (IN_PH()) { gdn_chunk_scan(F, args); __syncthreads(); gdn_scan_naive(F, args); }
            SEAM();
            if (IN_PH()) { mixer0_gate(F, args); }
            SEAM();
        } else {
            if (IN_PH()) { pg8::Gemm g{(const pg8::bf16_t*)(ws + WS_H), (const pg8::bf16_t*)(ws + WS_WIN1), MPROMPT, IN1, D}; pg8::StaticOrder S; S.init(MPROMPT, IN1, F.G, (int)blockIdx.x);
                pg8::EpiIn1 E{(pg8::bf16_t*)(ws + WS_PROJ), (pg8::bf16_t*)(ws + WS_PROJ) + (size_t)MP * D};
                pg8::gemm_phase<pg8::EpiIn1, pg8::StaticOrder, true, true>(F.lds + RING_OFF, g, S, E);
                skinny_phase<3>(F, (const bf16*)(ws + WS_H), (const bf16*)(ws + WS_WIN1), D, 96, nullptr, 0.f); }
            SEAM();
            if (IN_PH()) { mixer1_conv(F, args); }
            SEAM();
        }
        if (IN_PH()) { pg8::Gemm g{(const pg8::bf16_t*)(ws + WS_MIX), (const pg8::bf16_t*)(ws + (L == 0 ? WS_WOUT0 : WS_WOUT1)), MPROMPT, D, D}; pg8::StaticOrder S; S.init(MPROMPT, D, F.G, (int)blockIdx.x);
            pg8::EpiResid E{(float*)(ws + WS_X), modl + (size_t)(3 * SUB + 2) * D, 1.0f};
            pg8::gemm_phase<pg8::EpiResid, pg8::StaticOrder, true, true>(F.lds + RING_OFF, g, S, E);
            skinny_phase<1>(F, (const bf16*)(ws + WS_MIX), (const bf16*)(ws + (L == 0 ? WS_WOUT0 : WS_WOUT1)), D, 32, modl + (size_t)(3 * SUB + 2) * D, 1.0f); }
        SEAM();
    }
}

__global__ void __launch_bounds__(NWAVES * 64, 2) fwd(Args args) {
    extern __shared__ __attribute__((aligned(16))) unsigned char lds[];
    Frame F;
    F.lds = (LAS unsigned char*)lds;
    F.MISC = (volatile LAS unsigned*)(F.lds + MISC_OFF);
    F.tid = threadIdx.x; F.lane = F.tid & 63; F.wave = __builtin_amdgcn_readfirstlane(F.tid >> 6);
    F.G = gridDim.x; { const int bx = blockIdx.x; F.vcu = (F.G % 8 == 0) ? (bx % 8) * (F.G / 8) + bx / 8 : bx; }
    F.ws = args.ws; F.out = args.out;
    F.ctl = (gu32*)(args.ws + WS_CTL);
    for (int u = F.tid; u < (LDS_BYTES - LDSCTL_OFF) / 4; u += NWAVES * 64) ((LAS unsigned*)(F.lds + LDSCTL_OFF))[u] = 0u;
    __syncthreads();
    XcdBarrier bar; bar.bar = (unsigned*)(F.ctl + CW_BAR); bar.x = 0; bar.st = nullptr;
    if (MK_N_LAUNCHES == 1) bar = xcd_barrier_post((unsigned*)(F.ctl + CW_BAR), F.MISC + 8);

    const int lo = args.ph_lo, hi = args.ph_hi;
    int pid = 0;
    if (IN_PH()) { p0_weights(F, args); p0_mod(F, args); }
    SEAM();
    sublayer<0, 0>(F, args, bar, pid, lo, hi);
    sublayer<0, 1>(F, args, bar, pid, lo, hi);
    sublayer<0, 2>(F, args, bar, pid, lo, hi);
    sublayer<1, 0>(F, args, bar, pid, lo, hi);
    sublayer<1, 1>(F, args, bar, pid, lo, hi);
    sublayer<1, 2>(F, args, bar, pid, lo, hi);
    if (IN_PH()) { final_norm_phase(F, args); }
}
#undef IN_PH
#undef SEAM
constexpr int N_PHASES = 1 + (3 + 3 + 4 + 3) + (3 + 3 + 3 + 1) + 1;

extern "C" void kernel_launch(void* const* d_in, const int* in_sizes, int n_in, void* d_out, int out_size, void* d_ws, size_t ws_size, hipStream_t stream) {
    static int grid = 0;
    if (grid == 0) {
        if (n_in != 27 || out_size != (int)O_END || ws_size < WS_END) { fprintf(stderr, "kernel_launch: expected 27 inputs, %zu outputs, >= %zu B workspace; got %d, %d, %zu\n", (size_t)O_END, (size_t)WS_END, n_in, out_size, ws_size); grid = -1; return; }
        int dev = 0, cus = 0, per_cu = 0;
        if (hipGetDevice(&dev) != hipSuccess || hipDeviceGetAttribute(&cus, hipDeviceAttributeMultiprocessorCount, dev) != hipSuccess) { fprintf(stderr, "kernel_launch: device query failed\n"); grid = -1; return; }
        if (hipFuncSetAttribute((const void*)fwd, hipFuncAttributeMaxDynamicSharedMemorySize, LDS_BYTES) != hipSuccess) { fprintf(stderr, "kernel_launch: hipFuncSetAttribute failed\n"); grid = -1; return; }
        if (hipOccupancyMaxActiveBlocksPerMultiprocessor(&per_cu, (const void*)fwd, NWAVES * 64, LDS_BYTES) != hipSuccess || per_cu < 1)
            fprintf(stderr, "kernel_launch: note: occupancy query reports %d workgroups per CU\n", per_cu);
        (void)hipGetLastError();
        grid = cus;
    }
    if (grid < 0) return;
    if (hipMemsetAsync((char*)d_ws + WS_CTL, 0, CTL_ZERO_BYTES, stream) != hipSuccess) { fprintf(stderr, "kernel_launch: memset failed\n"); return; }
    Args a{};
    for (int i = 0; i < 27; ++i) a.in[i] = (const float*)d_in[i];
    a.out = (float*)d_out; a.ws = (unsigned char*)d_ws;
    if (MK_N_LAUNCHES == 1) {
        a.ph_lo = 0; a.ph_hi = N_PHASES;
        hipLaunchKernelGGL(fwd, dim3(grid), dim3(NWAVES * 64), LDS_BYTES, stream, a);
    } else {
        for (int p = 0; p < N_PHASES; ++p) { a.ph_lo = p; a.ph_hi = p + 1; hipLaunchKernelGGL(fwd, dim3(grid), dim3(NWAVES * 64), LDS_BYTES, stream, a); }
    }
    const hipError_t le = hipPeekAtLastError();
    if (le != hipSuccess) fprintf(stderr, "kernel_launch: launch failed: %s\n", hipGetErrorName(le));
}
```

Before: 4.244 ms.

## Rewrite SWA prompt on MFMA, vectorize weight conversion, restructure skinny GEMM loads

The prompt sliding-window attention is rewritten to run per-wave on 32x32 bf16 MFMA tiles, replacing the LDS-staged scalar dot products. It uses an identity-matrix MFMA to transpose V fragments. The weight transpose/convert pass now reads float4 rows directly with no LDS scratch. The skinny GEMM gets templated K-split and load batch sizes, with an optional atomic epilogue, and bf16 packing now uses the compiler's vector convert. Other smaller edits drop a split accumulator in the chunk prep and split the KK/KQ MFMA blocks. The risks are higher register pressure, and that P and V are rounded to bf16 inside the attention.

```diff
diff --git a/kernel.hip b/kernel.hip
--- a/kernel.hip
+++ b/kernel.hip
@@ -313,6 +313,7 @@
 typedef unsigned v2u __attribute__((ext_vector_type(2)));
 typedef float f32x4 __attribute__((ext_vector_type(4)));
 typedef float f32x2 __attribute__((ext_vector_type(2)));
+typedef __bf16 bf16x2t __attribute__((ext_vector_type(2)));
 typedef GAS unsigned gu32;
 typedef float f32x16 __attribute__((ext_vector_type(16)));
 typedef short bf16x8s __attribute__((ext_vector_type(8)));
@@ -320,7 +321,7 @@
 #define LDS_WAIT() asm volatile("s_waitcnt lgkmcnt(0)" ::: "memory")
 #define VM_WAIT() asm volatile("s_waitcnt vmcnt(0)" ::: "memory")
 __device__ __forceinline__ unsigned f2bf(float f) { unsigned u = __builtin_bit_cast(unsigned, f); return (u + 0x7fffu + ((u >> 16) & 1u)) >> 16; }
-__device__ __forceinline__ unsigned pk2(float lo, float hi) { return f2bf(lo) | (f2bf(hi) << 16); }
+__device__ __forceinline__ unsigned pk2(float lo, float hi) { const f32x2 v = {lo, hi}; return __builtin_bit_cast(unsigned, __builtin_convertvector(v, bf16x2t)); }
 __device__ __forceinline__ float bf_lo(unsigned w) { return __builtin_bit_cast(float, w << 16); }
 __device__ __forceinline__ float bf_hi(unsigned w) { return __builtin_bit_cast(float, w & 0xffff0000u); }
 __device__ __forceinline__ float bf2f(bf16 h) { return __builtin_bit_cast(float, (unsigned)h << 16); }
@@ -420,39 +421,40 @@
     if (rr < 2048) return rr;
     { const int q = rr - 2048, t = q >> 8, cc = q & 255; return cc < 128 ? 2048 + t * 128 + cc : 4096 + t * 128 + (cc - 128); }
 }
-__device__ __forceinline__ void p0_transpose_item(const float* W, int K, int N, bf16* WT, int kind, LAS float* scr, int item, int nblk, int lane) {
-    const int kb = item / nblk, nb = item % nblk, k0 = 64 * kb, n0 = 32 * nb;
-    const int sc = src_col(kind, n0 + (lane & 31));
-#pragma unroll 8
-    for (int i = 0; i < 32; ++i) { const int kk = 2 * i + (lane >> 5); scr[kk * 33 + (lane & 31)] = sc >= 0 ? W[(size_t)(k0 + kk) * N + sc] : 0.f; }
-    LDS_WAIT(); asm volatile("" ::: "memory");
-    const int c = lane & 7;
-#pragma unroll
-    for (int j = 0; j < 4; ++j) { const int n = (lane >> 3) + 8 * j; const LAS float* s = scr + (8 * c) * 33 + n;
-        v4u o; o.x = pk2(s[0 * 33], s[1 * 33]); o.y = pk2(s[2 * 33], s[3 * 33]); o.z = pk2(s[4 * 33], s[5 * 33]); o.w = pk2(s[6 * 33], s[7 * 33]);
-        *(GAS v4u*)(WT + (size_t)(n0 + n) * K + k0 + 8 * c) = o; }
-    LDS_WAIT(); asm volatile("" ::: "memory");
+__device__ __forceinline__ void p0_conv_task(const float* W, int K, int N, bf16* WT, int kind, int task, int nblk, int lane) {
+    const int kb = task / nblk, nb = task % nblk, rr0 = 256 * nb + 4 * lane;
+    const int sc = src_col(kind, rr0);
+    const float* src = W + (size_t)(64 * kb) * N + (sc >= 0 ? sc : 0);
+    bf16* dst = WT + (size_t)rr0 * K + 64 * kb;
+#pragma unroll 2
+    for (int ks = 0; ks < 8; ++ks) {
+        f32x4 v[8];
+#pragma unroll
+        for (int j = 0; j < 8; ++j) v[j] = sc >= 0 ? *(const f32x4*)(src + (size_t)(8 * ks + j) * N) : (f32x4){0.f, 0.f, 0.f, 0.f};
+#pragma unroll
+        for (int e = 0; e < 4; ++e) { v4u o; o.x = pk2(v[0][e], v[1][e]); o.y = pk2(v[2][e], v[3][e]); o.z = pk2(v[4][e], v[5][e]); o.w = pk2(v[6][e], v[7][e]);
+            *(GAS v4u*)(dst + (size_t)e * K + 8 * ks) = o; }
+    }
 }
 __device__ __forceinline__ void p0_weights(Frame& F, const Args& args) {
-    LAS float* scr = (LAS float*)(F.lds + RING_OFF + F.wave * 16384);
     const int gw = F.vcu * NWAVES + F.wave, NGW = F.G * NWAVES;
-    constexpr int I_UP = (D / 64) * (NUP / 32), I_DN = (FF / 64) * (D / 32), I_IN0 = (D / 64) * (IN0P / 32), I_O = (D / 64) * (D / 32), I_IN1 = (D / 64) * (IN1 / 32);
+    constexpr int I_UP = (D / 64) * (NUP / 256), I_DN = (FF / 64) * (D / 256), I_IN0 = (D / 64) * (IN0P / 256), I_O = (D / 64) * (D / 256), I_IN1 = (D / 64) * (IN1 / 256);
     constexpr int NITEMS = 4 * I_UP + 4 * I_DN + I_IN0 + I_O + I_IN1 + I_O;
     for (int it = gw; it < NITEMS; it += NGW) {
         int r = it;
         if (r < 4 * I_UP) { const int w = r / I_UP; r -= w * I_UP;
-            p0_transpose_item((args.in[16]) + (size_t)w * D * NUP, D, NUP, (bf16*)(F.ws + WS_WUP + w * WUP_STRIDE), 1, scr, r, NUP / 32, F.lane); continue; }
+            p0_conv_task((args.in[16]) + (size_t)w * D * NUP, D, NUP, (bf16*)(F.ws + WS_WUP + w * WUP_STRIDE), 1, r, NUP / 256, F.lane); continue; }
         r -= 4 * I_UP;
         if (r < 4 * I_DN) { const int w = r / I_DN; r -= w * I_DN;
-            p0_transpose_item((args.in[17]) + (size_t)w * FF * D, FF, D, (bf16*)(F.ws + WS_WDN + w * WDN_STRIDE), 0, scr, r, D / 32, F.lane); continue; }
+            p0_conv_task((args.in[17]) + (size_t)w * FF * D, FF, D, (bf16*)(F.ws + WS_WDN + w * WDN_STRIDE), 0, r, D / 256, F.lane); continue; }
         r -= 4 * I_DN;
-        if (r < I_IN0) { p0_transpose_item((args.in[18]), D, IN0, (bf16*)(F.ws + WS_WIN0), 2, scr, r, IN0P / 32, F.lane); continue; }
+        if (r < I_IN0) { p0_conv_task((args.in[18]), D, IN0, (bf16*)(F.ws + WS_WIN0), 2, r, IN0P / 256, F.lane); continue; }
         r -= I_IN0;
-        if (r < I_O) { p0_transpose_item((args.in[23]), D, D, (bf16*)(F.ws + WS_WOUT0), 0, scr, r, D / 32, F.lane); continue; }
+        if (r < I_O) { p0_conv_task((args.in[23]), D, D, (bf16*)(F.ws + WS_WOUT0), 0, r, D / 256, F.lane); continue; }
         r -= I_O;
-        if (r < I_IN1) { p0_transpose_item((args.in[24]), D, IN1, (bf16*)(F.ws + WS_WIN1), 3, scr, r, IN1 / 32, F.lane); continue; }
+        if (r < I_IN1) { p0_conv_task((args.in[24]), D, IN1, (bf16*)(F.ws + WS_WIN1), 3, r, IN1 / 256, F.lane); continue; }
         r -= I_IN1;
-        p0_transpose_item((args.in[26]), D, D, (bf16*)(F.ws + WS_WOUT1), 0, scr, r, D / 32, F.lane);
+        p0_conv_task((args.in[26]), D, D, (bf16*)(F.ws + WS_WOUT1), 0, r, D / 256, F.lane);
     }
 }
 __device__ __forceinline__ void p0_mod(Frame& F, const Args& args) {
@@ -559,56 +561,89 @@
             ((float*)(F.ws + WS_G))[(size_t)m * AH + h] = -__expf((args.in[20])[h]) * softplus_f(aa + (args.in[21])[h]); ((float*)(F.ws + WS_BETA))[(size_t)m * AH + h] = 1.0f / (1.0f + __expf(-bb)); }
     }
 }
+__device__ __forceinline__ unsigned cvtpk(float lo, float hi) { const f32x2 v = {lo, hi}; return __builtin_bit_cast(unsigned, __builtin_convertvector(v, bf16x2t)); }
+__device__ __forceinline__ int pos4(int k4) { const int g = (k4 >> 2) & 3; return (k4 & ~15) + 4 * (((g & 1) << 1) | (g >> 1)); }
+__device__ __forceinline__ bf16x8s pack8(const float (&x)[8]) { v4u w; w.x = cvtpk(x[0], x[1]); w.y = cvtpk(x[2], x[3]); w.z = cvtpk(x[4], x[5]); w.w = cvtpk(x[6], x[7]); return __builtin_bit_cast(bf16x8s, w); }
+#define MFMA32(a, b, c) __builtin_amdgcn_mfma_f32_32x32x16_bf16((a), (b), (c), 0, 0, 0)
+
 __device__ __forceinline__ void swa_prompt(Frame& F, const Args& args) {
-    LAS unsigned* Ks = (LAS unsigned*)(F.lds + RING_OFF);
-    LAS unsigned* Vs = (LAS unsigned*)(F.lds + RING_OFF + 25600);
-    LAS float* Qs = (LAS float*)(F.lds + RING_OFF + 51200);
-    LAS float* Ps = (LAS float*)(F.lds + RING_OFF + 51200 + 16384) + F.wave * 132;
-    for (int u = F.vcu; u < 1536; u += F.G) {
-        const int b = u / 768, r1 = u % 768, g = r1 >> 8, r2 = r1 & 255, hs = r2 >> 6, rb = r2 & 63;
-        const int d = swaD(g), nqb = 64 / d, res = rb / nqb, qb = rb % nqb, s0 = qb * 64;
+    const int gw = F.vcu * NWAVES + F.wave, NGW = F.G * NWAVES;
+    const bf16* PROJ = (const bf16*)(F.ws + WS_PROJ);
+    float* OBp = (float*)(F.ws + WS_OB); float* LSEp = (float*)(F.ws + WS_LSE);
+    for (int task = gw; task < 3072; task += NGW) {
+        int l = F.lane; asm volatile("" : "+v"(l));
+        const int r = l & 31, hh = l >> 5;
+        const int b = task / 1536, r1 = task % 1536, g = r1 >> 9, r2 = r1 & 511, hs = r2 >> 7, rb = r2 & 127;
+        const int d = swaD(g), nqb = 128 / d, res = rb / nqb, qb = rb % nqb, s0 = 32 * qb;
         const int hcol = (g * HPG + hs) * HD;
-        __syncthreads();
-        {
-            const int ch = F.tid & 7;
-#pragma unroll
-            for (int p = 0; p < 3; ++p) { const int j = (F.tid >> 3) + 64 * p, s = s0 - 128 + j;
-                v4u kv = (v4u){0u, 0u, 0u, 0u}, vv = kv;
-                if (s >= 0) { const bf16* rowp = ((bf16*)(F.ws + WS_PROJ)) + (size_t)(b * SEQ + res + d * s) * PLD + QB_OFF + hcol + 8 * ch; kv = *(const v4u*)(rowp + BW); vv = *(const v4u*)(rowp + 2 * BW); }
-                LAS unsigned* kd = Ks + j * 33 + 4 * ch; kd[0] = kv.x; kd[1] = kv.y; kd[2] = kv.z; kd[3] = kv.w;
-                LAS unsigned* vd = Vs + j * 33 + 4 * ch; vd[0] = vv.x; vd[1] = vv.y; vd[2] = vv.z; vd[3] = vv.w; }
-            { const int i = F.tid >> 3; const bf16* rowp = ((bf16*)(F.ws + WS_PROJ)) + (size_t)(b * SEQ + res + d * (s0 + i)) * PLD + QB_OFF + hcol + 8 * ch; const v4u qv = *(const v4u*)rowp;
-              LAS float* qd = Qs + i * 64 + 8 * ch;
-              qd[0] = bf_lo(qv.x) * B_SCALE; qd[1] = bf_hi(qv.x) * B_SCALE; qd[2] = bf_lo(qv.y) * B_SCALE; qd[3] = bf_hi(qv.y) * B_SCALE;
-              qd[4] = bf_lo(qv.z) * B_SCALE; qd[5] = bf_hi(qv.z) * B_SCALE; qd[6] = bf_lo(qv.w) * B_SCALE; qd[7] = bf_hi(qv.w) * B_SCALE; }
-        }
-        __syncthreads();
-        for (int qi = 0; qi < 8; ++qi) {
-            const int i = F.wave * 8 + qi;
-            const int j1 = i + F.lane, j2 = i + 64 + F.lane, j3 = i + 128;
-            float a1 = 0.f, a2 = 0.f;
-#pragma unroll 8
-            for (int c = 0; c < 32; ++c) { const f32x2 q = *(const LAS f32x2*)(Qs + i * 64 + 2 * c); const unsigned k1 = Ks[j1 * 33 + c], k2 = Ks[j2 * 33 + c];
-                a1 += q.x * bf_lo(k1) + q.y * bf_hi(k1); a2 += q.x * bf_lo(k2) + q.y * bf_hi(k2); }
-            float a3; { const unsigned k3 = Ks[j3 * 33 + (F.lane >> 1)]; const float kk = (F.lane & 1) ? bf_hi(k3) : bf_lo(k3); a3 = wave_sum(Qs[i * 64 + F.lane] * kk); }
-            if (s0 - 128 + j1 < 0) a1 = -INFINITY;
-            if (s0 - 128 + j2 < 0) a2 = -INFINITY;
-            const float mx = wave_max(fmaxf(fmaxf(a1, a2), a3));
-            const float p1 = __expf(a1 - mx), p2 = __expf(a2 - mx), p3 = __expf(a3 - mx);
-            const float den = wave_sum(p1 + p2) + p3, rden = 1.0f / den;
-            Ps[F.lane] = p1 * rden; Ps[64 + F.lane] = p2 * rden; if (F.lane == 0) Ps[128] = p3 * rden;
-            LDS_WAIT(); asm volatile("" ::: "memory");
-            float o = 0.f;
-            const LAS bf16* vcol = (const LAS bf16*)Vs + F.lane;
-#pragma unroll 4
-            for (int jj = 0; jj < 129; ++jj) o += Ps[jj] * bf2f(vcol[(i + jj) * 66]);
-            const size_t mq = (size_t)(b * SEQ + res + d * (s0 + i));
-            ((float*)(F.ws + WS_OB))[mq * BW + hcol + F.lane] = o;
-            if (F.lane == 0) ((float*)(F.ws + WS_LSE))[mq * 12 + g * HPG + hs] = mx + __logf(den);
-            LDS_WAIT(); asm volatile("" ::: "memory");
-        }
-    }
-    __syncthreads();
+        const size_t rowb = (size_t)b * SEQ + res;
+        bf16x8s idf[2];
+#pragma unroll
+        for (int s = 0; s < 2; ++s) { v4u w;
+            w.x = (16 * s + 8 * hh + 0 == r ? 0x3F80u : 0u) | (16 * s + 8 * hh + 1 == r ? 0x3F800000u : 0u); w.y = (16 * s + 8 * hh + 2 == r ? 0x3F80u : 0u) | (16 * s + 8 * hh + 3 == r ? 0x3F800000u : 0u);
+            w.z = (16 * s + 8 * hh + 4 == r ? 0x3F80u : 0u) | (16 * s + 8 * hh + 5 == r ? 0x3F800000u : 0u); w.w = (16 * s + 8 * hh + 6 == r ? 0x3F80u : 0u) | (16 * s + 8 * hh + 7 == r ? 0x3F800000u : 0u);
+            idf[s] = __builtin_bit_cast(bf16x8s, w); }
+        const bf16* qrow = PROJ + (rowb + (size_t)d * (s0 + r)) * PLD + QB_OFF + hcol + 8 * hh;
+        bf16x8s qf[4];
+#pragma unroll
+        for (int s4 = 0; s4 < 4; ++s4) qf[s4] = *(const bf16x8s*)(qrow + 16 * s4);
+        f32x16 T[5];
+#pragma unroll
+        for (int kt = 0; kt < 5; ++kt) {
+            const int sk = s0 - 128 + 32 * kt + r; const int skc = sk < 0 ? 0 : sk;
+            const bf16* krow = PROJ + (rowb + (size_t)d * skc) * PLD + QB_OFF + BW + hcol + 8 * hh;
+#pragma unroll
+            for (int i = 0; i < 16; ++i) T[kt][i] = 0.f;
+#pragma unroll
+            for (int s4 = 0; s4 < 4; ++s4) T[kt] = MFMA32(*(const bf16x8s*)(krow + 16 * s4), qf[s4], T[kt]);
+        }
+        float mx = -INFINITY;
+#pragma unroll
+        for (int kt = 0; kt < 5; ++kt)
+#pragma unroll
+            for (int i = 0; i < 16; ++i) { const int j = 32 * kt + (i & 3) + 8 * (i >> 2) + 4 * hh;
+                const bool ok = (j >= r) && (j <= r + 128) && (s0 - 128 + j >= 0);
+                const float v = ok ? T[kt][i] * B_SCALE : -INFINITY; T[kt][i] = v; mx = fmaxf(mx, v); }
+        mx = fmaxf(mx, __shfl_xor(mx, 32));
+        float sum = 0.f;
+#pragma unroll
+        for (int kt = 0; kt < 5; ++kt)
+#pragma unroll
+            for (int i = 0; i < 16; ++i) { const float p = __expf(T[kt][i] - mx); T[kt][i] = p; sum += p; }
+        sum += __shfl_xor(sum, 32);
+        const float rinv = 1.0f / sum;
+        const size_t mq = rowb + (size_t)d * (s0 + r);
+        if (hh == 0) LSEp[mq * 12 + g * HPG + hs] = mx + __logf(sum);
+        f32x16 O[2];
+#pragma unroll
+        for (int dt = 0; dt < 2; ++dt)
+#pragma unroll
+            for (int i = 0; i < 16; ++i) O[dt][i] = 0.f;
+#pragma unroll
+        for (int kt = 0; kt < 5; ++kt) {
+            const int sk = s0 - 128 + 32 * kt + r; const int skc = sk < 0 ? 0 : sk;
+            const bf16* vrow = PROJ + (rowb + (size_t)d * skc) * PLD + QB_OFF + 2 * BW + hcol + 8 * hh;
+            bf16x8s pa[2];
+#pragma unroll
+            for (int s2 = 0; s2 < 2; ++s2) { const float x[8] = {T[kt][8 * s2] * rinv, T[kt][8 * s2 + 1] * rinv, T[kt][8 * s2 + 2] * rinv, T[kt][8 * s2 + 3] * rinv, T[kt][8 * s2 + 4] * rinv, T[kt][8 * s2 + 5] * rinv, T[kt][8 * s2 + 6] * rinv, T[kt][8 * s2 + 7] * rinv}; pa[s2] = pack8(x); }
+#pragma unroll
+            for (int dt = 0; dt < 2; ++dt) {
+                f32x16 XV;
+#pragma unroll
+                for (int i = 0; i < 16; ++i) XV[i] = 0.f;
+#pragma unroll
+                for (int s2 = 0; s2 < 2; ++s2) XV = MFMA32(*(const bf16x8s*)(vrow + 32 * dt + 16 * s2), idf[s2], XV);
+#pragma unroll
+                for (int s2 = 0; s2 < 2; ++s2) { const float x[8] = {XV[8 * s2], XV[8 * s2 + 1], XV[8 * s2 + 2], XV[8 * s2 + 3], XV[8 * s2 + 4], XV[8 * s2 + 5], XV[8 * s2 + 6], XV[8 * s2 + 7]};
+                    O[dt] = MFMA32(pa[s2], pack8(x), O[dt]); }
+            }
+        }
+#pragma unroll
+        for (int dt = 0; dt < 2; ++dt)
+#pragma unroll
+            for (int i = 0; i < 16; ++i) { const int qi = (i & 3) + 8 * (i >> 2) + 4 * hh;
+                OBp[(rowb + (size_t)d * (s0 + qi)) * BW + hcol + 32 * dt + r] = O[dt][i]; }
+    }
 }
 __device__ __forceinline__ void swa_sample(Frame& F, const Args& args) {
     LAS float* Ps = (LAS float*)(F.lds + RING_OFF + 51200 + 16384) + F.wave * 132;
@@ -728,11 +763,6 @@
     __syncthreads();
 }
 
-__device__ __forceinline__ unsigned cvtpk(float lo, float hi) { unsigned r; asm("v_cvt_pk_bf16_f32 %0, %1, %2" : "=v"(r) : "v"(lo), "v"(hi)); return r; }
-__device__ __forceinline__ int pos4(int k4) { const int g = (k4 >> 2) & 3; return (k4 & ~15) + 4 * (((g & 1) << 1) | (g >> 1)); }
-__device__ __forceinline__ bf16x8s pack8(const float (&x)[8]) { v4u w; w.x = cvtpk(x[0], x[1]); w.y = cvtpk(x[2], x[3]); w.z = cvtpk(x[4], x[5]); w.w = cvtpk(x[6], x[7]); return __builtin_bit_cast(bf16x8s, w); }
-#define MFMA32(a, b, c) __builtin_amdgcn_mfma_f32_32x32x16_bf16((a), (b), (c), 0, 0, 0)
-
 __device__ __forceinline__ void gdn_chunk_prep(Frame& F, const Args& args) {
     const int gw = F.vcu * NWAVES + F.wave, NGW = F.G * NWAVES;
     LAS float* ALDS = (LAS float*)(F.lds + RING_OFF + F.wave * 16384);
@@ -760,22 +790,32 @@
         }
         LDS_WAIT(); asm volatile("" ::: "memory");
         const bf16* qp = QKVC + (size_t)(mbase + r) * 3840 + h * ADK + 8 * hh;
-        f32x16 KK00, KK10, KK11, KQ00, KQ01, KQ11;
-#pragma unroll
-        for (int i = 0; i < 16; ++i) { KK00[i] = 0.f; KK10[i] = 0.f; KK11[i] = 0.f; KQ00[i] = 0.f; KQ01[i] = 0.f; KQ11[i] = 0.f; }
-#pragma unroll 2
-        for (int s = 0; s < 8; ++s) {
-            const bf16x8s kf0 = *(const bf16x8s*)(qp + AW + 16 * s), kf1 = *(const bf16x8s*)(qp + AW + 32 * 3840 + 16 * s);
-            const bf16x8s qf0 = *(const bf16x8s*)(qp + 16 * s), qf1 = *(const bf16x8s*)(qp + 32 * 3840 + 16 * s);
-            KK00 = MFMA32(kf0, kf0, KK00); KK10 = MFMA32(kf1, kf0, KK10); KK11 = MFMA32(kf1, kf1, KK11);
-            KQ00 = MFMA32(kf0, qf0, KQ00); KQ01 = MFMA32(kf0, qf1, KQ01); KQ11 = MFMA32(kf1, qf1, KQ11);
-        }
+        {
+            f32x16 KK00, KK10, KK11;
+#pragma unroll
+            for (int i = 0; i < 16; ++i) { KK00[i] = 0.f; KK10[i] = 0.f; KK11[i] = 0.f; }
+#pragma unroll 4
+            for (int s = 0; s < 8; ++s) {
+                const bf16x8s kf0 = *(const bf16x8s*)(qp + AW + 16 * s), kf1 = *(const bf16x8s*)(qp + AW + 32 * 3840 + 16 * s);
+                KK00 = MFMA32(kf0, kf0, KK00); KK10 = MFMA32(kf1, kf0, KK10); KK11 = MFMA32(kf1, kf1, KK11);
+            }
 #define GDN_A_TILE(acc, mt, nt) do { const int col = 32 * (nt) + r; const float gamc = GAM[col]; \
             _Pragma("unroll") for (int i4 = 0; i4 < 4; ++i4) { const int rb = 32 * (mt) + 8 * i4 + 4 * hh; const f32x4 gr = *(const LAS f32x4*)(GAM + rb), br = *(const LAS f32x4*)(BET + rb); \
                 _Pragma("unroll") for (int e = 0; e < 4; ++e) { const int row = rb + e; ALDS[row * 64 + col] = row > col ? br[e] * acc[4 * i4 + e] * __expf(gr[e] - gamc) : 0.f; } } } while (0)
-        GDN_A_TILE(KK00, 0, 0); GDN_A_TILE(KK10, 1, 0); GDN_A_TILE(KK11, 1, 1);
+            GDN_A_TILE(KK00, 0, 0); GDN_A_TILE(KK10, 1, 0); GDN_A_TILE(KK11, 1, 1);
 #undef GDN_A_TILE
+        }
+        asm volatile("" ::: "memory");
         {
+            f32x16 KQ00, KQ01, KQ11;
+#pragma unroll
+            for (int i = 0; i < 16; ++i) { KQ00[i] = 0.f; KQ01[i] = 0.f; KQ11[i] = 0.f; }
+#pragma unroll 4
+            for (int s = 0; s < 8; ++s) {
+                const bf16x8s kf0 = *(const bf16x8s*)(qp + AW + 16 * s), kf1 = *(const bf16x8s*)(qp + AW + 32 * 3840 + 16 * s);
+                const bf16x8s qf0 = *(const bf16x8s*)(qp + 16 * s), qf1 = *(const bf16x8s*)(qp + 32 * 3840 + 16 * s);
+                KQ00 = MFMA32(kf0, qf0, KQ00); KQ01 = MFMA32(kf0, qf1, KQ01); KQ11 = MFMA32(kf1, qf1, KQ11);
+            }
             bf16* QK = (bf16*)(cb + CHK_QK);
 #define GDN_QK_TILE(acc, jt, it, zero) do { const int i_ = 32 * (it) + r; const float gami = GAM[i_]; \
             _Pragma("unroll") for (int i4 = 0; i4 < 4; ++i4) { const int j4 = 32 * (jt) + 8 * i4 + 4 * hh; const f32x4 gj = *(const LAS f32x4*)(GAM + j4); float x[4]; \
@@ -788,12 +828,12 @@
         float t[64];
 #pragma unroll
         for (int i = 0; i < 64; ++i) {
-            float s0 = 0.f, s1 = 0.f;
+            float s0 = 0.f;
 #pragma unroll
             for (int jq = 0; jq < (i + 3) / 4; ++jq) { const f32x4 a = *(const LAS f32x4*)(ALDS + i * 64 + 4 * jq);
 #pragma unroll
-                for (int e = 0; e < 4; ++e) if (4 * jq + e < i) { if (jq & 1) s1 += a[e] * t[4 * jq + e]; else s0 += a[e] * t[4 * jq + e]; } }
-            t[i] = (l == i ? 1.f : 0.f) - (s0 + s1);
+                for (int e = 0; e < 4; ++e) if (4 * jq + e < i) s0 = __builtin_fmaf(a[e], t[4 * jq + e], s0); }
+            t[i] = (l == i ? 1.f : 0.f) - s0;
         }
         asm volatile("" ::: "memory");
         {
@@ -1021,35 +1061,32 @@
 }
 
 
-template <int MODE>
+template <int MODE, int KSPLIT, int NSB>
 __device__ __forceinline__ void skinny_phase(Frame& F, const bf16* Abase, const bf16* Bt, const int K, const int ntasks, const float* gate, const float scale) {
+    static_assert(KSPLIT == 1 || MODE == 1, "only the residual epilogue accumulates");
     LAS float* T = (LAS float*)(F.lds + RING_OFF);
-    const int r = F.lane & 31, h = F.lane >> 5, kw = K >> 3, nb = kw >> 6;
+    const int r = F.lane & 31, h = F.lane >> 5, kw = K / (8 * KSPLIT), ns = kw >> 4;
     unsigned char* ws = F.ws;
-    for (int tsk = F.G - 1 - (int)blockIdx.x; tsk < ntasks; tsk += F.G) {
+    for (int tk_ = F.G - 1 - (int)blockIdx.x; tk_ < ntasks * KSPLIT; tk_ += F.G) {
+        const int tsk = tk_ / KSPLIT, kq = tk_ % KSPLIT;
         int row0, row1;
         if (MODE == 0) { row0 = 256 * (tsk >> 2) + 32 * (tsk & 3); row1 = row0 + 128; }
         else if (MODE == 3 && tsk >= 32) { const int j = tsk - 32; row0 = 256 * (8 + (j >> 2)) + 32 * (j & 3); row1 = row0 + 128; }
         else { row0 = 64 * tsk; row1 = row0 + 32; }
-        const bf16* w0 = Bt + (size_t)(row0 + r) * K + F.wave * kw + 8 * h;
-        const bf16* w1 = Bt + (size_t)(row1 + r) * K + F.wave * kw + 8 * h;
-        const bf16* tk = Abase + (size_t)(MPROMPT + r) * K + F.wave * kw + 8 * h;
+        const int kbeg = (kq * 8 + F.wave) * kw + 8 * h;
+        const bf16* w0 = Bt + (size_t)(row0 + r) * K + kbeg;
+        const bf16* w1 = Bt + (size_t)(row1 + r) * K + kbeg;
+        const bf16* tk = Abase + (size_t)(MPROMPT + r) * K + kbeg;
         f32x16 acc0, acc1;
 #pragma unroll
         for (int i = 0; i < 16; ++i) { acc0[i] = 0.f; acc1[i] = 0.f; }
-        bf16x8s ca0[4], ca1[4], cb[4];
-#pragma unroll
-        for (int s4 = 0; s4 < 4; ++s4) { ca0[s4] = *(const bf16x8s*)(w0 + 16 * s4); ca1[s4] = *(const bf16x8s*)(w1 + 16 * s4); cb[s4] = *(const bf16x8s*)(tk + 16 * s4); }
 #pragma unroll 1
-        for (int bi = 0; bi < nb; ++bi) {
-            bf16x8s na0[4], na1[4], nbb[4];
-            const int ko = (bi + 1 < nb) ? (bi + 1) * 64 : bi * 64;
-#pragma unroll
-            for (int s4 = 0; s4 < 4; ++s4) { na0[s4] = *(const bf16x8s*)(w0 + ko + 16 * s4); na1[s4] = *(const bf16x8s*)(w1 + ko + 16 * s4); nbb[s4] = *(const bf16x8s*)(tk + ko + 16 * s4); }
-#pragma unroll
-            for (int s4 = 0; s4 < 4; ++s4) { acc0 = __builtin_amdgcn_mfma_f32_32x32x16_bf16(ca0[s4], cb[s4], acc0, 0, 0, 0); acc1 = __builtin_amdgcn_mfma_f32_32x32x16_bf16(ca1[s4], cb[s4], acc1, 0, 0, 0); }
-#pragma unroll
-            for (int s4 = 0; s4 < 4; ++s4) { ca0[s4] = na0[s4]; ca1[s4] = na1[s4]; cb[s4] = nbb[s4]; }
+        for (int s0 = 0; s0 < ns; s0 += NSB) {
+            bf16x8s a0[NSB], a1[NSB], bb[NSB];
+#pragma unroll
+            for (int s = 0; s < NSB; ++s) { a0[s] = *(const bf16x8s*)(w0 + 16 * (s0 + s)); a1[s] = *(const bf16x8s*)(w1 + 16 * (s0 + s)); bb[s] = *(const bf16x8s*)(tk + 16 * (s0 + s)); }
+#pragma unroll
+            for (int s = 0; s < NSB; ++s) { acc0 = __builtin_amdgcn_mfma_f32_32x32x16_bf16(a0[s], bb[s], acc0, 0, 0, 0); acc1 = __builtin_amdgcn_mfma_f32_32x32x16_bf16(a1[s], bb[s], acc1, 0, 0, 0); }
         }
         __syncthreads();
 #pragma unroll
@@ -1070,7 +1107,9 @@
         else if (MODE == 1) { const int seq = pg8::seq_of_row(row);
 #pragma unroll
             for (int t = 0; t < 2; ++t) { const int col = (t ? row1 : row0) + n0; float* xp = (float*)(ws + WS_X) + (size_t)row * D + col; const float* gp = gate + (size_t)seq * NMOD + col;
-                f32x2 xv = *(f32x2*)xp; const f32x2 gv = *(const f32x2*)gp; xv.x += scale * gv.x * v[t][0]; xv.y += scale * gv.y * v[t][1]; *(f32x2*)xp = xv; } }
+                const f32x2 gv = *(const f32x2*)gp;
+                if (KSPLIT == 1) { f32x2 xv = *(f32x2*)xp; xv.x += scale * gv.x * v[t][0]; xv.y += scale * gv.y * v[t][1]; *(f32x2*)xp = xv; }
+                else { __hip_atomic_fetch_add(xp, scale * gv.x * v[t][0], __ATOMIC_RELAXED, __HIP_MEMORY_SCOPE_AGENT); __hip_atomic_fetch_add(xp + 1, scale * gv.y * v[t][1], __ATOMIC_RELAXED, __HIP_MEMORY_SCOPE_AGENT); } } }
         else if (MODE == 2) {
             if (row0 < PLD) {
 #pragma unroll
@@ -1100,19 +1139,19 @@
         if (IN_PH()) { pg8::Gemm g{(const pg8::bf16_t*)(ws + WS_H), (const pg8::bf16_t*)(ws + WS_WUP + (size_t)(L * 2 + f) * WUP_STRIDE), MPROMPT, NUP, D}; pg8::StaticOrder S; S.init(MPROMPT, NUP, F.G, (int)blockIdx.x);
             pg8::EpiSwiglu E{(pg8::bf16_t*)(ws + WS_ACT), FF};
             pg8::gemm_phase<pg8::EpiSwiglu, pg8::StaticOrder, true, true>(F.lds + RING_OFF, g, S, E);
-            skinny_phase<0>(F, (const bf16*)(ws + WS_H), (const bf16*)(ws + WS_WUP + (size_t)(L * 2 + f) * WUP_STRIDE), D, 176, nullptr, 0.f); }
+            skinny_phase<0, 1, 8>(F, (const bf16*)(ws + WS_H), (const bf16*)(ws + WS_WUP + (size_t)(L * 2 + f) * WUP_STRIDE), D, 176, nullptr, 0.f); }
         SEAM();
         if (IN_PH()) { pg8::Gemm g{(const pg8::bf16_t*)(ws + WS_ACT), (const pg8::bf16_t*)(ws + WS_WDN + (size_t)(L * 2 + f) * WDN_STRIDE), MPROMPT, D, FF}; pg8::StaticOrder S; S.init(MPROMPT, D, F.G, (int)blockIdx.x);
             pg8::EpiResid E{(float*)(ws + WS_X), modl + (size_t)(3 * SUB + 2) * D, 0.5f};
             pg8::gemm_phase<pg8::EpiResid, pg8::StaticOrder, true, true>(F.lds + RING_OFF, g, S, E);
-            skinny_phase<1>(F, (const bf16*)(ws + WS_ACT), (const bf16*)(ws + WS_WDN + (size_t)(L * 2 + f) * WDN_STRIDE), FF, 32, modl + (size_t)(3 * SUB + 2) * D, 0.5f); }
+            skinny_phase<1, 1, 11>(F, (const bf16*)(ws + WS_ACT), (const bf16*)(ws + WS_WDN + (size_t)(L * 2 + f) * WDN_STRIDE), FF, 32, modl + (size_t)(3 * SUB + 2) * D, 0.5f); }
         SEAM();
     } else {
         if constexpr (L == 0) {
             if (IN_PH()) { pg8::Gemm g{(const pg8::bf16_t*)(ws + WS_H), (const pg8::bf16_t*)(ws + WS_WIN0), MPROMPT, IN0P, D}; pg8::StaticOrder S; S.init(MPROMPT, IN0P, F.G, (int)blockIdx.x);
                 pg8::EpiIn0 E{(pg8::bf16_t*)(ws + WS_PROJ), PLD, (float*)(ws + WS_AB)};
                 pg8::gemm_phase<pg8::EpiIn0, pg8::StaticOrder, true, true>(F.lds + RING_OFF, g, S, E);
-                skinny_phase<2>(F, (const bf16*)(ws + WS_H), (const bf16*)(ws + WS_WIN0), D, 117, nullptr, 0.f); }
+                skinny_phase<2, 1, 8>(F, (const bf16*)(ws + WS_H), (const bf16*)(ws + WS_WIN0), D, 117, nullptr, 0.f); }
             SEAM();
             if (IN_PH()) { gdn_prep(F, args); swa_prompt(F, args); swa_sample(F, args); mixer0_copies(F, args); }
             SEAM();
@@ -1126,7 +1165,7 @@
             if (IN_PH()) { pg8::Gemm g{(const pg8::bf16_t*)(ws + WS_H), (const pg8::bf16_t*)(ws + WS_WIN1), MPROMPT, IN1, D}; pg8::StaticOrder S; S.init(MPROMPT, IN1, F.G, (int)blockIdx.x);
                 pg8::EpiIn1 E{(pg8::bf16_t*)(ws + WS_PROJ), (pg8::bf16_t*)(ws + WS_PROJ) + (size_t)MP * D};
                 pg8::gemm_phase<pg8::EpiIn1, pg8::StaticOrder, true, true>(F.lds + RING_OFF, g, S, E);
-                skinny_phase<3>(F, (const bf16*)(ws + WS_H), (const bf16*)(ws + WS_WIN1), D, 96, nullptr, 0.f); }
+                skinny_phase<3, 1, 8>(F, (const bf16*)(ws + WS_H), (const bf16*)(ws + WS_WIN1), D, 96, nullptr, 0.f); }
             SEAM();
             if (IN_PH()) { mixer1_conv(F, args); }
             SEAM();
@@ -1134,7 +1173,7 @@
         if (IN_PH()) { pg8::Gemm g{(const pg8::bf16_t*)(ws + WS_MIX), (const pg8::bf16_t*)(ws + (L == 0 ? WS_WOUT0 : WS_WOUT1)), MPROMPT, D, D}; pg8::StaticOrder S; S.init(MPROMPT, D, F.G, (int)blockIdx.x);
             pg8::EpiResid E{(float*)(ws + WS_X), modl + (size_t)(3 * SUB + 2) * D, 1.0f};
             pg8::gemm_phase<pg8::EpiResid, pg8::StaticOrder, true, true>(F.lds + RING_OFF, g, S, E);
-            skinny_phase<1>(F, (const bf16*)(ws + WS_MIX), (const bf16*)(ws + (L == 0 ? WS_WOUT0 : WS_WOUT1)), D, 32, modl + (size_t)(3 * SUB + 2) * D, 1.0f); }
+            skinny_phase<1, 1, 8>(F, (const bf16*)(ws + WS_MIX), (const bf16*)(ws + (L == 0 ? WS_WOUT0 : WS_WOUT1)), D, 32, modl + (size_t)(3 * SUB + 2) * D, 1.0f); }
         SEAM();
     }
 }
```

After: 3.905 ms. 8.0% less time.
